# Kernel tuning notes

Measured on AMD Instinct MI355X. Metric: run time of the kernel, lower is better.

The kernel has to match this reference:

```python
"""Hybrid bidirectional encoder trunk: DEPTH macaron layers with three parallel token mixers.

Per layer:
  x = x + 0.5 * SwiGLU_1(RMSNorm(x))
  h = RMSNorm(x);  z = h @ W_in  (single combined projection, columns partitioned among all head groups)
  A: differential attention (4 heads, two softmax maps per head, learned lambda, ALiBi, per-head subln)
  B: windowed GQA (8 q heads / 2 kv heads, |t-s|<=128, banded 128-blocks, per-head sink logit, ALiBi)
  C: multi-head latent attention (low-rank q and kv compression, decoupled shared rotary key)
  each branch -> D_MODEL via its own projection, merged by per-channel sigmoid gates from h, summed,
  then one output projection; x = x + merged
  x = x + 0.5 * SwiGLU_2(RMSNorm(x))
Final RMSNorm.
Input x: (BATCH, SEQ, D_MODEL) float32. Output: (BATCH, SEQ, D_MODEL).
"""
import math
import jax, jax.numpy as jnp
from jax import lax

D_MODEL = 1024
BATCH = 2
SEQ = 8192
DEPTH = 4

A_HEADS = 4
A_QK_DIM = 64
A_V_DIM = 2 * A_QK_DIM
B_Q_HEADS = 8
B_KV_HEADS = 2
B_HEAD_DIM = 64
WINDOW = 128
BAND_BLOCK = 128
C_HEADS = 4
C_Q_RANK = 384
C_KV_RANK = 256
C_NOPE_DIM = 128
C_ROPE_DIM = 64
C_V_DIM = 128
ROPE_THETA = 10000.0
Q_BLOCK = 128
MIX_WIDTH = 512
N_BRANCH = 3
D_FF = 2816
EPS = 1e-6
NEG_INF = -1e30

A_QK_COLS = A_HEADS * 2 * A_QK_DIM
A_V_COLS = A_HEADS * A_V_DIM
B_Q_COLS = B_Q_HEADS * B_HEAD_DIM
B_KV_COLS = B_KV_HEADS * B_HEAD_DIM
IN_SPLIT_SIZES = (A_QK_COLS, A_QK_COLS, A_V_COLS, B_Q_COLS, B_KV_COLS, B_KV_COLS, C_Q_RANK, C_KV_RANK, C_ROPE_DIM)
IN_COLS = sum(IN_SPLIT_SIZES)


def rms_norm(x, g):
    x32 = x.astype(jnp.float32)
    y = x32 * lax.rsqrt(jnp.mean(x32 * x32, axis=-1, keepdims=True) + EPS) * g.astype(jnp.float32)
    return y.astype(x.dtype)


def swiglu(h, w13, w2):
    a, g = jnp.split(h @ w13, 2, axis=-1)
    return (jax.nn.silu(a) * g) @ w2


def alibi_slopes(n):
    return 2.0 ** (-8.0 * jnp.arange(1, n + 1, dtype=jnp.float32) / n)


def rope(x, cos, sin):
    x1, x2 = jnp.split(x, 2, axis=-1)
    c = cos[None, :, None, :].astype(x.dtype)
    s = sin[None, :, None, :].astype(x.dtype)
    return jnp.concatenate([x1 * c - x2 * s, x1 * s + x2 * c], axis=-1)


def _split_cols(z):
    outs, off = [], 0
    for size in IN_SPLIT_SIZES:
        outs.append(z[..., off:off + size])
        off += size
    return outs


def _query_blocks(t):
    b, s = t.shape[:2]
    return jnp.moveaxis(t.reshape((b, s // Q_BLOCK, Q_BLOCK) + t.shape[2:]), 1, 0)


def _from_blocks(t):
    t = jnp.moveaxis(t, 0, 1)
    return t.reshape((t.shape[0], t.shape[1] * t.shape[2]) + t.shape[3:])


def diff_attention(q, k, v, lam, lam_init, subln_g, slopes):
    b, s_len = q.shape[:2]
    scale = A_QK_DIM ** -0.5
    key_pos = jnp.arange(s_len, dtype=jnp.float32)

    def block(args):
        qb, start = args
        sc = jnp.einsum('bqhmd,bkhmd->bhmqk', qb, k).astype(jnp.float32) * scale
        qpos = start + jnp.arange(Q_BLOCK, dtype=jnp.float32)
        dist = jnp.abs(qpos[:, None] - key_pos[None, :])
        sc = sc - slopes[None, :, None, None, None] * dist
        p = jax.nn.softmax(sc, axis=-1).astype(v.dtype)
        o = jnp.einsum('bhmqk,bkhe->bqhme', p, v)
        return (o[..., 0, :] - lam * o[..., 1, :]).astype(v.dtype)

    starts = jnp.arange(s_len // Q_BLOCK, dtype=jnp.float32) * Q_BLOCK
    o = _from_blocks(lax.map(block, (_query_blocks(q), starts)))
    o = rms_norm(o, subln_g) * (1.0 - lam_init)
    return o.reshape(b, s_len, A_HEADS * A_V_DIM)


def window_gqa(q, k, v, sinks, slopes):
    b, s_len = q.shape[:2]
    nb = s_len // BAND_BLOCK
    g = B_Q_HEADS // B_KV_HEADS
    qb = q.reshape(b, nb, BAND_BLOCK, B_KV_HEADS, g, B_HEAD_DIM)

    def band(t):
        tp = jnp.pad(t, ((0, 0), (BAND_BLOCK, BAND_BLOCK), (0, 0), (0, 0)))
        tp = tp.reshape(b, nb + 2, BAND_BLOCK, B_KV_HEADS, B_HEAD_DIM)
        return jnp.concatenate([tp[:, :-2], tp[:, 1:-1], tp[:, 2:]], axis=2)

    kb, vb = band(k), band(v)
    sc = jnp.einsum('bnqhgd,bnkhd->bnhgqk', qb, kb).astype(jnp.float32) * (B_HEAD_DIM ** -0.5)
    qi = jnp.arange(BAND_BLOCK)
    kj = jnp.arange(3 * BAND_BLOCK) - BAND_BLOCK
    rel = kj[None, :] - qi[:, None]
    kpos = jnp.arange(nb)[:, None] * BAND_BLOCK + kj[None, :]
    valid = (jnp.abs(rel) <= WINDOW)[None] & ((kpos >= 0) & (kpos < s_len))[:, None, :]
    bias = -slopes.reshape(B_KV_HEADS, g)[:, :, None, None] * jnp.abs(rel).astype(jnp.float32)
    sc = jnp.where(valid[None, :, None, None], sc + bias, NEG_INF)
    sink = jnp.broadcast_to(sinks.astype(jnp.float32).reshape(B_KV_HEADS, g)[None, None, :, :, None, None], sc.shape[:-1] + (1,))
    p = jax.nn.softmax(jnp.concatenate([sc, sink], axis=-1), axis=-1)[..., :-1].astype(v.dtype)
    o = jnp.einsum('bnhgqk,bnkhd->bnqhgd', p, vb)
    return o.reshape(b, s_len, B_Q_HEADS * B_HEAD_DIM)


def mla(c_q, c_kv, k_rope, q_norm_g, w_uq, kv_norm_g, w_ukv, cos, sin):
    b, s_len = c_q.shape[:2]
    q = jnp.einsum('bsr,rhe->bshe', rms_norm(c_q, q_norm_g), w_uq)
    q_nope, q_pe = q[..., :C_NOPE_DIM], rope(q[..., C_NOPE_DIM:], cos, sin)
    kv = jnp.einsum('bsr,rhe->bshe', rms_norm(c_kv, kv_norm_g), w_ukv)
    k_nope, v = kv[..., :C_NOPE_DIM], kv[..., C_NOPE_DIM:]
    k_pe = rope(k_rope[:, :, None, :], cos, sin)[:, :, 0, :]
    scale = (C_NOPE_DIM + C_ROPE_DIM) ** -0.5

    def block(args):
        qn, qp = args
        sc = (jnp.einsum('bqhd,bkhd->bhqk', qn, k_nope) + jnp.einsum('bqhd,bkd->bhqk', qp, k_pe)).astype(jnp.float32) * scale
        p = jax.nn.softmax(sc, axis=-1).astype(v.dtype)
        return jnp.einsum('bhqk,bkhd->bqhd', p, v)

    o = _from_blocks(lax.map(block, (_query_blocks(q_nope), _query_blocks(q_pe))))
    return o.reshape(b, s_len, C_HEADS * C_V_DIM)


def setup_inputs(seed: int = 0) -> dict:
    key = jax.random.key(seed)
    ks = jax.random.split(key, 24)

    def nrm(k, shape, scale):
        return jax.random.normal(k, shape, jnp.float32) * scale

    def gain(k, shape):
        return 1.0 + 0.05 * jax.random.normal(k, shape, jnp.float32)

    L, D, F = DEPTH, D_MODEL, D_FF
    return {
        "x": nrm(ks[0], (BATCH, SEQ, D), 1.0),
        "ffn1_norm": gain(ks[1], (L, D)),
        "ffn1_w13": nrm(ks[2], (L, D, 2 * F), D ** -0.5),
        "ffn1_w2": nrm(ks[3], (L, F, D), F ** -0.5),
        "mix_norm": gain(ks[4], (L, D)),
        "w_in": nrm(ks[5], (L, D, IN_COLS), D ** -0.5),
        "w_gate": nrm(ks[6], (L, D, N_BRANCH * D), D ** -0.5),
        "b_gate": nrm(ks[7], (L, N_BRANCH * D), 0.01),
        "a_lambda": nrm(ks[8], (L, 4, A_QK_DIM), 0.1),
        "a_subln": gain(ks[9], (L, A_V_DIM)),
        "b_sinks": nrm(ks[10], (L, B_Q_HEADS), 0.5),
        "c_q_norm": gain(ks[11], (L, C_Q_RANK)),
        "c_w_uq": nrm(ks[12], (L, C_Q_RANK, C_HEADS, C_NOPE_DIM + C_ROPE_DIM), C_Q_RANK ** -0.5),
        "c_kv_norm": gain(ks[13], (L, C_KV_RANK)),
        "c_w_ukv": nrm(ks[14], (L, C_KV_RANK, C_HEADS, C_NOPE_DIM + C_V_DIM), C_KV_RANK ** -0.5),
        "w_branch": nrm(ks[15], (L, N_BRANCH, MIX_WIDTH, D), MIX_WIDTH ** -0.5),
        "w_out": nrm(ks[16], (L, D, D), D ** -0.5),
        "ffn2_norm": gain(ks[17], (L, D)),
        "ffn2_w13": nrm(ks[18], (L, D, 2 * F), D ** -0.5),
        "ffn2_w2": nrm(ks[19], (L, F, D), F ** -0.5),
        "final_norm": gain(ks[20], (D,)),
    }


def reference(x, ffn1_norm, ffn1_w13, ffn1_w2, mix_norm, w_in, w_gate, b_gate, a_lambda, a_subln, b_sinks, c_q_norm, c_w_uq, c_kv_norm, c_w_ukv, w_branch, w_out, ffn2_norm, ffn2_w13, ffn2_w2, final_norm):
    b, s_len, _ = x.shape
    pos = jnp.arange(s_len, dtype=jnp.float32)
    inv_freq = ROPE_THETA ** (-jnp.arange(0, C_ROPE_DIM, 2, dtype=jnp.float32) / C_ROPE_DIM)
    ang = pos[:, None] * inv_freq[None, :]
    cos, sin = jnp.cos(ang), jnp.sin(ang)
    slopes_a = alibi_slopes(A_HEADS)
    slopes_b = alibi_slopes(B_Q_HEADS)

    for l in range(DEPTH):
        x = x + 0.5 * swiglu(rms_norm(x, ffn1_norm[l]), ffn1_w13[l], ffn1_w2[l])

        h = rms_norm(x, mix_norm[l])
        aq, ak, av, bq, bk, bv, cq, ckv, ckr = _split_cols(h @ w_in[l])

        lam_init = 0.8 - 0.6 * math.exp(-0.3 * l)
        lp = a_lambda[l].astype(jnp.float32)
        lam = jnp.exp(jnp.sum(lp[0] * lp[1])) - jnp.exp(jnp.sum(lp[2] * lp[3])) + lam_init
        oa = diff_attention(aq.reshape(b, s_len, A_HEADS, 2, A_QK_DIM),
                            ak.reshape(b, s_len, A_HEADS, 2, A_QK_DIM),
                            av.reshape(b, s_len, A_HEADS, A_V_DIM),
                            lam, lam_init, a_subln[l], slopes_a)
        ob = window_gqa(bq.reshape(b, s_len, B_Q_HEADS, B_HEAD_DIM),
                        bk.reshape(b, s_len, B_KV_HEADS, B_HEAD_DIM),
                        bv.reshape(b, s_len, B_KV_HEADS, B_HEAD_DIM),
                        b_sinks[l], slopes_b)
        oc = mla(cq, ckv, ckr, c_q_norm[l], c_w_uq[l], c_kv_norm[l], c_w_ukv[l], cos, sin)

        branches = jnp.stack([oa, ob, oc], axis=2)
        proj = jnp.einsum('bsnw,nwd->bsnd', branches, w_branch[l])
        gates = jax.nn.sigmoid(h @ w_gate[l] + b_gate[l]).reshape(b, s_len, N_BRANCH, D_MODEL)
        x = x + jnp.sum(gates * proj, axis=2) @ w_out[l]

        x = x + 0.5 * swiglu(rms_norm(x, ffn2_norm[l]), ffn2_w13[l], ffn2_w2[l])

    return rms_norm(x, final_norm)
```

## Files before the change

### kernel.hip

```cpp
#include <hip/hip_runtime.h>
#include <hip/hip_cooperative_groups.h>
#include <cstdio>
#include <cstdint>
namespace cg = cooperative_groups;

#define LAS __attribute__((address_space(3)))
#define GAS __attribute__((address_space(1)))
typedef unsigned short bf16_t;
typedef short bf16x8 __attribute__((ext_vector_type(8)));
typedef short s16x4 __attribute__((ext_vector_type(4)));
typedef float f32x4 __attribute__((ext_vector_type(4)));
typedef float f32x16 __attribute__((ext_vector_type(16)));
typedef unsigned u32x4 __attribute__((ext_vector_type(4)));
typedef unsigned u32x2 __attribute__((ext_vector_type(2)));

constexpr int M_TOK = 16384, SEQ = 8192, DM = 1024, FF = 2816, DEPTH = 4;
constexpr int ZC = 3072;
constexpr int Z_AQ = 0, Z_AK = 512, Z_AV = 1024, Z_BQ = 1536, Z_BK = 2048, Z_BV = 2176, Z_CQ = 2304, Z_CKV = 2688, Z_CKR = 2944;
constexpr float EPS = 1e-6f;
constexpr float LOG2E = 1.4426950408889634f;

constexpr size_t MiB = 1u << 20;
constexpr size_t WS_W13A = 0, WS_W2A = 11 * MiB, WS_W13B = 33 * MiB / 2, WS_W2B = 55 * MiB / 2, WS_WIG = 33 * MiB, WS_WUQ = 45 * MiB,
                 WS_WUKV = 46 * MiB, WS_WB = 47 * MiB, WS_WO = 50 * MiB;
constexpr size_t WS_BAR = 54 * MiB, BAR_BYTES = 65536;
constexpr size_t WS_XB = 56 * MiB, WS_SSQ = 88 * MiB, WS_SSQZ = 89 * MiB, WS_ROPE = 91 * MiB;
constexpr size_t WS_R0 = 96 * MiB;
constexpr size_t WS_G = 192 * MiB, WS_QC = 288 * MiB, WS_KC = 312 * MiB, WS_VC = 336 * MiB, WS_O3 = 352 * MiB, WS_SCR = 400 * MiB, WS_END = 432 * MiB;

typedef float f32x2_t __attribute__((ext_vector_type(2)));
typedef __bf16 bf16x2_t __attribute__((ext_vector_type(2)));
__device__ __forceinline__ unsigned cvt_pk_bf16(float lo, float hi) { f32x2_t v = {lo, hi}; bf16x2_t b = __builtin_convertvector(v, bf16x2_t); return __builtin_bit_cast(unsigned, b); }
__device__ __forceinline__ int lane_id() { int r; asm volatile("v_mbcnt_lo_u32_b32 %0, -1, 0\n\tv_mbcnt_hi_u32_b32 %0, -1, %0" : "=v"(r)); return r; }
__device__ __forceinline__ float uni(float x) { return __int_as_float(__builtin_amdgcn_readfirstlane(__float_as_int(x))); }
__device__ __forceinline__ float bf16_lo(unsigned w) { return __uint_as_float(w << 16); }
__device__ __forceinline__ float bf16_hi(unsigned w) { return __uint_as_float(w & 0xffff0000u); }
__device__ __forceinline__ float fast_rsq(float x) { return __builtin_amdgcn_rsqf(x); }
__device__ __forceinline__ float sum4(f32x4 a) { return (a.x + a.y) + (a.z + a.w); }
__device__ __forceinline__ float dot4(f32x4 a) { return (a.x * a.x + a.y * a.y) + (a.z * a.z + a.w * a.w); }

namespace pg8 {
constexpr int BM = 256, BK = 64, HALF = 128, HTB = HALF * BK * 2, STAGE_BYTES = 8 * HTB, NXCD = 8, WGM = 8;
__host__ __device__ __forceinline__ int lds_byte(int r, int c) { const int st = (r >> 4) * 2 + (c >> 5), rr = r & 15, cc = c & 31, ob = rr * 64 + cc * 2; return st * 1024 + (ob ^ (((ob >> 9) & 1) << 5)); }
__host__ __device__ __forceinline__ void stage_rc(int b, int& R, int& C) { const int st = b / 1024, sb = b % 1024, swz = sb ^ (((sb >> 9) & 1) << 5); R = (st >> 1) * 16 + swz / 64; C = (st & 1) * 32 + (swz % 64) / 2; }
__host__ __device__ __forceinline__ int perm32(int rho) { const int n = rho >> 4, i = rho & 15; return 8 * (i >> 2) + 4 * n + (i & 3); }

struct Unit { int pm, pn; };
struct Gemm { const bf16_t* A; const bf16_t* Bt; int M, N, K, lda, a_pn_shift, a_pn_stride; };

struct StaticOrder {
    int nM, nN, nwg, G, c;
    __device__ void init(int M, int N, int G_, int c_) { nM = M / BM; nN = N / BM; nwg = nM * nN; G = G_; c = c_; }
    __device__ bool next(int i, Unit& u) const {
        const long L = (long)i * G + c; if (L >= nwg) return false;
        int wgid = (int)L; { const int q = nwg / NXCD, r = nwg % NXCD, xcd = wgid % NXCD, off = wgid / NXCD; wgid = (xcd < r ? xcd * (q + 1) : r * (q + 1) + (xcd - r) * q) + off; }
        const int nig = WGM * nN, gid = wgid / nig, fm = gid * WGM, gsz = (nM - fm) < WGM ? (nM - fm) : WGM;
        u.pm = fm + ((wgid % nig) % gsz); u.pn = (wgid % nig) / gsz; return true;
    }
};
struct BranchOrder {
    StaticOrder so;
    __device__ void init(int G_, int c_) { so.init(M_TOK, DM, G_, c_); }
    __device__ bool next(int i, Unit& u) const { const int j = i / 3, n = i - 3 * j; Unit b; if (!so.next(j, b)) return false; u.pm = b.pm; u.pn = n * 4 + b.pn; return true; }
};

template <class Epi, class Sched>
__device__ __forceinline__ void gemm_phase(LAS unsigned char* lds, const Gemm g, const Sched& S, const Epi& E, int wave_) {
    int tid = wave_ * 64 + lane_id(); asm volatile("" : "+v"(tid));
    const int wid = __builtin_amdgcn_readfirstlane(tid >> 6), lane = tid & 63, wr = wid >> 2, wc = wid & 3, fr = lane & 15, fq = lane >> 4;
    const int K = g.K, nt = K / BK, lda = g.lda;
    const bf16_t* gA = g.A; const bf16_t* gB = g.Bt; asm volatile("" : "+s"(gA), "+s"(gB));
    unsigned voffA[2], voffB[2];
#pragma unroll
    for (int i = 0; i < 2; ++i) { int R, C; stage_rc(tid * 16 + i * 8192, R, C); const int Rb = Epi::PERM ? ((R & ~31) + perm32(R & 31)) : R;
        voffA[i] = (unsigned)(R * lda + C) * 2u; voffB[i] = (unsigned)(Rb * K + C) * 2u; }
    const size_t kstep = (size_t)(BK * 2);
    const size_t hstepA = (size_t)HALF * lda * 2, hstepB = (size_t)HALF * K * 2;
    const size_t tstepA = 2 * hstepA, tstepB = 2 * hstepB;
    const unsigned ldsw = (unsigned)wid * 1024u;
    const int aoff = lds_byte(wr * 64 + fr, fq * 8), boff = lds_byte(wc * 32 + fr, fq * 8);
#define PG8_SA(b, h) (((b) * 2 + (h)) * HTB)
#define PG8_SB(b, h) ((4 + (b) * 2 + (h)) * HTB)
#define PG8_STAGE(bufoff, gbase, voff) do { _Pragma("unroll") for (int _i = 0; _i < 2; ++_i) \
        __builtin_amdgcn_global_load_lds((const unsigned*)((const char*)(gbase) + (voff)[_i]), (LAS unsigned*)(lds + (bufoff) + ldsw + _i * 8192), 16, 0, 0); } while (0)
#define PG8_LDA(dst, b, h) do { _Pragma("unroll") for (int m = 0; m < 4; ++m) _Pragma("unroll") for (int k = 0; k < 2; ++k) dst[m][k] = *(const LAS bf16x8*)(lds + PG8_SA(b, h) + aoff + m * 2048 + k * 1024); } while (0)
#define PG8_LDB(dst, b, h) do { _Pragma("unroll") for (int n = 0; n < 2; ++n) _Pragma("unroll") for (int k = 0; k < 2; ++k) dst[n][k] = *(const LAS bf16x8*)(lds + PG8_SB(b, h) + boff + n * 2048 + k * 1024); } while (0)
#define PG8_MMA(ai, bj, At, Bt) do { __builtin_amdgcn_s_setprio(1); _Pragma("unroll") for (int m = 0; m < 4; ++m) _Pragma("unroll") for (int n = 0; n < 2; ++n) _Pragma("unroll") for (int k = 0; k < 2; ++k) \
        acc[ai][bj][m][n] = __builtin_amdgcn_mfma_f32_16x16x32_bf16(Bt[n][k], At[m][k], acc[ai][bj][m][n], 0, 0, 0); __builtin_amdgcn_s_setprio(0); } while (0)
#define PG8_WAIT_V(n) asm volatile("s_waitcnt vmcnt(" #n ")" ::: "memory")
#define PG8_WAIT_L(n) asm volatile("s_waitcnt lgkmcnt(" #n ")" ::: "memory")
#define PG8_BAR __builtin_amdgcn_s_barrier()
#define PG8_SCHED __builtin_amdgcn_sched_barrier(0)
#define PG8_APTR(u) ((const char*)gA + (size_t)(u).pm * tstepA + (size_t)((u).pn >> g.a_pn_shift) * (size_t)g.a_pn_stride)
    Unit cur, nxt; int ui = 0;
    if (!S.next(0, cur)) return;
    f32x4 acc[2][2][4][2];
#pragma unroll
    for (int a = 0; a < 2; ++a)
#pragma unroll
        for (int b = 0; b < 2; ++b)
#pragma unroll
            for (int m = 0; m < 4; ++m)
#pragma unroll
                for (int n = 0; n < 2; ++n) acc[a][b][m][n] = (f32x4){0.f, 0.f, 0.f, 0.f};
    bf16x8 At[4][2], B0[2][2], B1[2][2];
    const char* cA = PG8_APTR(cur); const char* cB = (const char*)gB + (size_t)cur.pn * tstepB;
    PG8_STAGE(PG8_SB(0, 0), cB, voffB); PG8_STAGE(PG8_SB(0, 1), cB + hstepB, voffB); PG8_STAGE(PG8_SA(0, 0), cA, voffA); PG8_STAGE(PG8_SA(0, 1), cA + hstepA, voffA);
    if (wr == 1) PG8_BAR;
    PG8_WAIT_V(2); PG8_BAR;
    PG8_STAGE(PG8_SB(1, 0), cB + kstep, voffB); PG8_STAGE(PG8_SA(1, 0), cA + kstep, voffA); PG8_STAGE(PG8_SB(1, 1), cB + hstepB + kstep, voffB);
    PG8_WAIT_V(6); PG8_BAR;
    for (;;) {
        const bool has_next = S.next(ui + 1, nxt);
        const char* nA = has_next ? PG8_APTR(nxt) : cA; const char* nB = has_next ? (const char*)gB + (size_t)nxt.pn * tstepB : cB;
        for (int t = 0; t < nt; t += 2) {
            const bool last = (t == nt - 2);
            const char* a1 = cA + (size_t)(t + 1) * kstep;
            const char* a2 = last ? nA : cA + (size_t)(t + 2) * kstep; const char* b2 = last ? nB : cB + (size_t)(t + 2) * kstep;
            const char* a3 = a2 + kstep; const char* b3 = b2 + kstep;
            PG8_LDB(B0, 0, 0); PG8_LDB(B1, 0, 1); PG8_SCHED; PG8_LDA(At, 0, 0); PG8_STAGE(PG8_SA(1, 1), a1 + hstepA, voffA);
            PG8_WAIT_V(8); PG8_WAIT_L(0); PG8_BAR; PG8_MMA(0, 0, At, B0); PG8_MMA(0, 1, At, B1); PG8_BAR; PG8_SCHED;
            PG8_LDA(At, 0, 1); PG8_STAGE(PG8_SB(0, 0), b2, voffB); PG8_STAGE(PG8_SB(0, 1), b2 + hstepB, voffB); PG8_STAGE(PG8_SA(0, 0), a2, voffA);
            PG8_WAIT_V(8); PG8_WAIT_L(0); PG8_BAR; PG8_MMA(1, 0, At, B0); PG8_MMA(1, 1, At, B1); PG8_BAR; PG8_SCHED;
            PG8_LDB(B0, 1, 0); PG8_LDB(B1, 1, 1); PG8_SCHED; PG8_LDA(At, 1, 0); PG8_STAGE(PG8_SA(0, 1), a2 + hstepA, voffA);
            PG8_WAIT_V(8); PG8_WAIT_L(0); PG8_BAR; PG8_MMA(0, 0, At, B0); PG8_MMA(0, 1, At, B1); PG8_BAR; PG8_SCHED;
            PG8_LDA(At, 1, 1); PG8_STAGE(PG8_SB(1, 0), b3, voffB); PG8_STAGE(PG8_SB(1, 1), b3 + hstepB, voffB); PG8_STAGE(PG8_SA(1, 0), a3, voffA);
            PG8_WAIT_V(8); PG8_WAIT_L(0); PG8_BAR; PG8_MMA(1, 0, At, B0); PG8_MMA(1, 1, At, B1); PG8_BAR; PG8_SCHED;
        }
        if (wr == 0) PG8_BAR;
        E(acc, cur, wr, wc, fr, fq);
        if (!has_next) break;
#pragma unroll
        for (int a = 0; a < 2; ++a)
#pragma unroll
            for (int b = 0; b < 2; ++b)
#pragma unroll
                for (int m = 0; m < 4; ++m)
#pragma unroll
                    for (int n = 0; n < 2; ++n) acc[a][b][m][n] = (f32x4){0.f, 0.f, 0.f, 0.f};
        cur = nxt; cA = nA; cB = nB; ++ui;
        if (wr == 1) PG8_BAR;
    }
    PG8_WAIT_V(0);
    PG8_BAR;
#undef PG8_SA
#undef PG8_SB
#undef PG8_STAGE
#undef PG8_LDA
#undef PG8_LDB
#undef PG8_MMA
#undef PG8_WAIT_V
#undef PG8_WAIT_L
#undef PG8_BAR
#undef PG8_SCHED
#undef PG8_APTR
}
}

typedef f32x4 Acc[2][2][4][2];
__device__ __forceinline__ float rinv_sum(const float* p, int n4, float invn) {
    float s = 0.f;
#pragma unroll
    for (int i = 0; i < 5; ++i) if (i < n4) s += sum4(*(const f32x4*)(p + 4 * i));
    return fast_rsq(s * invn + EPS);
}
__device__ __forceinline__ float silu_mul(float a, float g) { return a * __builtin_amdgcn_rcpf(1.f + __builtin_amdgcn_exp2f(-a * LOG2E)) * g; }
__device__ __forceinline__ float sigmoidf(float a) { return __builtin_amdgcn_rcpf(1.f + __builtin_amdgcn_exp2f(-a * LOG2E)); }
__device__ __forceinline__ u32x4 pack8(f32x4 v0, f32x4 v1) { u32x4 w; w.x = cvt_pk_bf16(v0[0], v0[1]); w.y = cvt_pk_bf16(v0[2], v0[3]); w.z = cvt_pk_bf16(v1[0], v1[1]); w.w = cvt_pk_bf16(v1[2], v1[3]); return w; }

struct EpiSwiGLU {
    static constexpr bool PERM = true;
    bf16_t* H; const float* ssq;
    __device__ __forceinline__ void operator()(const Acc& acc, const pg8::Unit& u, int wr, int wc, int fr, int fq) const {
        const int row0 = u.pm * 256 + wr * 64 + fr, col0 = u.pn * 128 + wc * 32 + 8 * fq;
#pragma unroll
        for (int ai = 0; ai < 2; ++ai)
#pragma unroll
            for (int m = 0; m < 4; ++m) { const int row = row0 + ai * 128 + m * 16; const float r = rinv_sum(ssq + (size_t)row * 16, 4, 1.f / DM);
                f32x4 h0, h1;
#pragma unroll
                for (int j = 0; j < 4; ++j) { h0[j] = silu_mul(acc[ai][0][m][0][j] * r, acc[ai][1][m][0][j] * r); h1[j] = silu_mul(acc[ai][0][m][1][j] * r, acc[ai][1][m][1][j] * r); }
                *(u32x4*)(H + (size_t)row * FF + col0) = pack8(h0, h1); asm volatile("" ::: "memory"); }
    }
};
struct EpiResid {
    static constexpr bool PERM = false;
    float* x; bf16_t* xb; float* ssq; float coef;
    __device__ __forceinline__ void operator()(const Acc& acc, const pg8::Unit& u, int wr, int wc, int fr, int fq) const {
        const int row0 = u.pm * 256 + wr * 64 + fr, col0 = u.pn * 256 + wc * 32 + 4 * fq;
#pragma unroll
        for (int ai = 0; ai < 2; ++ai) {
            f32x4 xv[4][2][2];
#pragma unroll
            for (int m = 0; m < 4; ++m)
#pragma unroll
                for (int bj = 0; bj < 2; ++bj)
#pragma unroll
                    for (int n = 0; n < 2; ++n) xv[m][bj][n] = *(const f32x4*)(x + (size_t)(row0 + ai * 128 + m * 16) * DM + col0 + bj * 128 + n * 16);
#pragma unroll
            for (int m = 0; m < 4; ++m) { const int row = row0 + ai * 128 + m * 16; float s = 0.f;
#pragma unroll
                for (int bj = 0; bj < 2; ++bj)
#pragma unroll
                    for (int n = 0; n < 2; ++n) { const size_t off = (size_t)row * DM + col0 + bj * 128 + n * 16;
                        const f32x4 v = xv[m][bj][n] + acc[ai][bj][m][n] * coef;
                        *(f32x4*)(x + off) = v; s += dot4(v);
                        u32x2 w; w.x = cvt_pk_bf16(v[0], v[1]); w.y = cvt_pk_bf16(v[2], v[3]); *(u32x2*)(xb + off) = w; }
                s += __shfl_xor(s, 16); s += __shfl_xor(s, 32);
                if (fq == 0) ssq[(size_t)row * 16 + u.pn * 4 + wc] = s; }
            asm volatile("" ::: "memory"); }
    }
};
struct EpiInProj {
    static constexpr bool PERM = true;
    bf16_t* Z; bf16_t* Gt; bf16_t* KC; const float* ssq; float* ssqz; const float* bgate; const float* ropeC; const float* ropeS;
    __device__ __forceinline__ void operator()(const Acc& acc, const pg8::Unit& u, int wr, int wc, int fr, int fq) const {
        const int row0 = u.pm * 256 + wr * 64 + fr, cw = wc * 32 + 8 * fq;
        if (u.pn < 12) {
#pragma unroll
            for (int ai = 0; ai < 2; ++ai)
#pragma unroll
                for (int m = 0; m < 4; ++m) { const int row = row0 + ai * 128 + m * 16; const float r = rinv_sum(ssq + (size_t)row * 16, 4, 1.f / DM);
#pragma unroll
                    for (int bj = 0; bj < 2; ++bj) { f32x4 v0 = acc[ai][bj][m][0] * r, v1 = acc[ai][bj][m][1] * r;
                        if (u.pn >= 9) { float s = dot4(v0) + dot4(v1); s += __shfl_xor(s, 16); s += __shfl_xor(s, 32);
                            if (fq == 0) ssqz[(size_t)row * 24 + (u.pn - 9) * 8 + bj * 4 + wc] = s; }
                        if (u.pn == 11 && bj == 1 && wc < 2) {
                            const int pos = row & (SEQ - 1), j0 = 16 * wc + 4 * fq;
                            const f32x4 c = *(const f32x4*)(ropeC + pos * 32 + j0), s = *(const f32x4*)(ropeS + pos * 32 + j0);
                            f32x4 o0, o1;
                            o0[0] = v0[0] * c[0] - v0[1] * s[0]; o0[1] = v0[0] * s[0] + v0[1] * c[0]; o0[2] = v0[2] * c[1] - v0[3] * s[1]; o0[3] = v0[2] * s[1] + v0[3] * c[1];
                            o1[0] = v1[0] * c[2] - v1[1] * s[2]; o1[1] = v1[0] * s[2] + v1[1] * c[2]; o1[2] = v1[2] * c[3] - v1[3] * s[3]; o1[3] = v1[2] * s[3] + v1[3] * c[3];
                            const u32x4 w = pack8(o0, o1);
#pragma unroll
                            for (int h = 0; h < 4; ++h) *(u32x4*)(KC + (size_t)row * 768 + h * 192 + 128 + cw) = w;
                        }
                        *(u32x4*)(Z + (size_t)row * ZC + u.pn * 256 + bj * 128 + cw) = pack8(v0, v1); } asm volatile("" ::: "memory"); }
        } else {
            const int gc0 = (u.pn - 12) * 256 + cw;
#pragma unroll
            for (int bj = 0; bj < 2; ++bj) { const f32x4 b0 = *(const f32x4*)(bgate + gc0 + bj * 128), b1 = *(const f32x4*)(bgate + gc0 + bj * 128 + 4);
#pragma unroll
                for (int ai = 0; ai < 2; ++ai)
#pragma unroll
                    for (int m = 0; m < 4; ++m) { const int row = row0 + ai * 128 + m * 16; const float r = rinv_sum(ssq + (size_t)row * 16, 4, 1.f / DM);
                        f32x4 v0 = acc[ai][bj][m][0] * r + b0, v1 = acc[ai][bj][m][1] * r + b1;
#pragma unroll
                        for (int j = 0; j < 4; ++j) { v0[j] = sigmoidf(v0[j]); v1[j] = sigmoidf(v1[j]); }
                        *(u32x4*)(Gt + (size_t)row * 3072 + gc0 + bj * 128) = pack8(v0, v1); asm volatile("" ::: "memory"); } }
        }
    }
};
struct EpiUQ {
    static constexpr bool PERM = true;
    bf16_t* QC; const float* ssqz; const float* ropeC; const float* ropeS;
    __device__ __forceinline__ void operator()(const Acc& acc, const pg8::Unit& u, int wr, int wc, int fr, int fq) const {
        const int row0 = u.pm * 256 + wr * 64 + fr;
#pragma unroll
        for (int ai = 0; ai < 2; ++ai)
#pragma unroll
            for (int m = 0; m < 4; ++m) { const int row = row0 + ai * 128 + m * 16; const float r = rinv_sum(ssqz + (size_t)row * 24, 3, 1.f / 384.f);
#pragma unroll
                for (int bj = 0; bj < 2; ++bj) { const int c = u.pn * 256 + bj * 128 + wc * 32 + 8 * fq; const int e = c % 192;
                    f32x4 v0 = acc[ai][bj][m][0] * r, v1 = acc[ai][bj][m][1] * r;
                    if (e >= 128) { const int pos = row & (SEQ - 1), j0 = (e - 128) >> 1;
                        const f32x4 cc = *(const f32x4*)(ropeC + pos * 32 + j0), s = *(const f32x4*)(ropeS + pos * 32 + j0);
                        f32x4 o0, o1;
                        o0[0] = v0[0] * cc[0] - v0[1] * s[0]; o0[1] = v0[0] * s[0] + v0[1] * cc[0]; o0[2] = v0[2] * cc[1] - v0[3] * s[1]; o0[3] = v0[2] * s[1] + v0[3] * cc[1];
                        o1[0] = v1[0] * cc[2] - v1[1] * s[2]; o1[1] = v1[0] * s[2] + v1[1] * cc[2]; o1[2] = v1[2] * cc[3] - v1[3] * s[3]; o1[3] = v1[2] * s[3] + v1[3] * cc[3];
                        v0 = o0; v1 = o1; }
                    *(u32x4*)(QC + (size_t)row * 768 + c) = pack8(v0, v1); } asm volatile("" ::: "memory"); }
    }
};
struct EpiUKV {
    static constexpr bool PERM = true;
    bf16_t* KC; bf16_t* VC; const float* ssqz;
    __device__ __forceinline__ void operator()(const Acc& acc, const pg8::Unit& u, int wr, int wc, int fr, int fq) const {
        const int row0 = u.pm * 256 + wr * 64 + fr, cw = wc * 32 + 8 * fq, h = u.pn;
#pragma unroll
        for (int ai = 0; ai < 2; ++ai)
#pragma unroll
            for (int m = 0; m < 4; ++m) { const int row = row0 + ai * 128 + m * 16; const float r = rinv_sum(ssqz + (size_t)row * 24 + 12, 2, 1.f / 256.f);
                *(u32x4*)(KC + (size_t)row * 768 + h * 192 + cw) = pack8(acc[ai][0][m][0] * r, acc[ai][0][m][1] * r);
                *(u32x4*)(VC + (size_t)row * 512 + h * 128 + cw) = pack8(acc[ai][1][m][0] * r, acc[ai][1][m][1] * r); asm volatile("" ::: "memory"); }
    }
};
struct EpiGateAcc {
    static constexpr bool PERM = false;
    const bf16_t* Gt; float* mg; bf16_t* MB;
    __device__ __forceinline__ void operator()(const Acc& acc, const pg8::Unit& u, int wr, int wc, int fr, int fq) const {
        const int nb = u.pn >> 2, pno = u.pn & 3;
        const int row0 = u.pm * 256 + wr * 64 + fr, col0 = pno * 256 + wc * 32 + 4 * fq;
#pragma unroll
        for (int ai = 0; ai < 2; ++ai)
#pragma unroll
            for (int m = 0; m < 4; ++m) { const int row = row0 + ai * 128 + m * 16;
#pragma unroll
                for (int bj = 0; bj < 2; ++bj)
#pragma unroll
                    for (int n = 0; n < 2; ++n) { const int col = col0 + bj * 128 + n * 16; const size_t off = (size_t)row * DM + col;
                        const u32x2 gw = *(const u32x2*)(Gt + (size_t)row * 3072 + nb * 1024 + col);
                        f32x4 v = acc[ai][bj][m][n]; v[0] *= bf16_lo(gw.x); v[1] *= bf16_hi(gw.x); v[2] *= bf16_lo(gw.y); v[3] *= bf16_hi(gw.y);
                        if (nb > 0) v += *(const f32x4*)(mg + off);
                        if (nb < 2) *(f32x4*)(mg + off) = v;
                        else { u32x2 w; w.x = cvt_pk_bf16(v[0], v[1]); w.y = cvt_pk_bf16(v[2], v[3]); *(u32x2*)(MB + off) = w; } } asm volatile("" ::: "memory"); }
    }
};

#ifdef A_SIMPLE
#define ATT_A_BODY att::attn_body_simple<64, 128, 1, ZC, ZC, ZC>
#else
#define ATT_A_BODY att::attn_body<64, 128, 1, 2, ZC, ZC, ZC>
#endif
namespace att {
#define SBAR() __builtin_amdgcn_sched_barrier(0)
__device__ __forceinline__ int crow(int r, int hi) { return (r & 3) + 8 * (r >> 2) + 4 * hi; }
template <int DQK> __device__ __forceinline__ int kswz(int row, int colB) { return row * (DQK * 2) + (colB ^ (((row >> 1) & 7) << 4)); }
template <int DV> __device__ __forceinline__ int v_st(int k, int c) { constexpr int NCB = DV / 32; const int kk = (k & ~0xC) | ((k & 4) << 1) | ((k & 8) >> 1); return ((kk >> 3) * NCB + (c >> 5)) * 512 + ((kk & 7) * 32 + (c & 31)) * 2; }
__device__ __forceinline__ int v_rd_base(int lane) { return ((lane & 3) << 3) | (((lane >> 2) & 3) << 6) | (((lane >> 4) & 1) << 5) | (((lane >> 5) & 1) << 8); }
template <int DV> constexpr int v_rd_off(int d0, int ks, int half) { return d0 * 512 + ks * (2 * (DV / 32) * 512) + half * ((DV / 32) * 512); }
template <int OFF> __device__ __forceinline__ s16x4 tr_read(int vb) { s16x4 r; asm volatile("ds_read_b64_tr_b16 %0, %1 offset:%2" : "=&v"(r) : "v"(vb), "i"(OFF) : "memory"); return r; }

__device__ __forceinline__ void partialSM(f32x16& p0, f32x16& p1, float& m_reg, float& mn, float& alpha, float C, float thr) {
    float pmax = p0[0];
#pragma unroll
    for (int r = 1; r < 16; ++r) pmax = fmaxf(pmax, p0[r]);
#pragma unroll
    for (int r = 0; r < 16; ++r) pmax = fmaxf(pmax, p1[r]);
    { auto rr = __builtin_amdgcn_permlane32_swap(__float_as_uint(pmax), __float_as_uint(pmax), false, false); pmax = fmaxf(__uint_as_float(rr[0]), __uint_as_float(rr[1])); }
    if (__builtin_expect(__all(pmax - m_reg <= thr), 1)) { mn = m_reg; alpha = 1.f; }
    else { mn = fmaxf(m_reg, pmax); alpha = __builtin_amdgcn_exp2f((m_reg - mn) * C); m_reg = mn; }
    const float mnC = mn < -1e29f ? 0.f : -mn * C;
#pragma unroll
    for (int r = 0; r < 16; ++r) p0[r] = fmaf(p0[r], C, mnC);
#pragma unroll
    for (int r = 0; r < 16; ++r) p1[r] = fmaf(p1[r], C, mnC);
#pragma unroll
    for (int r = 0; r < 16; ++r) p0[r] = __builtin_amdgcn_exp2f(p0[r]);
}
__device__ __forceinline__ void finishSM(f32x16& p0, f32x16& p1, float alpha, float& l_reg, bf16x8& pa0, bf16x8& pa1, bf16x8& pa2, bf16x8& pa3) {
#pragma unroll
    for (int r = 0; r < 16; ++r) p1[r] = __builtin_amdgcn_exp2f(p1[r]);
    float ps = 0;
#pragma unroll
    for (int r = 0; r < 16; ++r) ps += p0[r];
#pragma unroll
    for (int r = 0; r < 16; ++r) ps += p1[r];
    { auto rr = __builtin_amdgcn_permlane32_swap(__float_as_uint(ps), __float_as_uint(ps), false, false); ps = __uint_as_float(rr[0]) + __uint_as_float(rr[1]); }
    l_reg = l_reg * alpha + ps;
#define PK4(P, BASE, OUT) do { unsigned a0 = cvt_pk_bf16(P[BASE + 0], P[BASE + 1]), a1 = cvt_pk_bf16(P[BASE + 2], P[BASE + 3]);   \
    unsigned b0 = cvt_pk_bf16(P[BASE + 4], P[BASE + 5]), b1 = cvt_pk_bf16(P[BASE + 6], P[BASE + 7]);                              \
    auto r0 = __builtin_amdgcn_permlane32_swap(a0, b0, false, false); auto r1 = __builtin_amdgcn_permlane32_swap(a1, b1, false, false); \
    u32x4 w = {r0[0], r1[0], r0[1], r1[1]}; OUT = *reinterpret_cast<bf16x8*>(&w); } while (0)
    PK4(p0, 0, pa0); PK4(p0, 8, pa1); PK4(p1, 0, pa2); PK4(p1, 8, pa3);
#undef PK4
}
template <int DQK, int MODE, int NQR = DQK / 16> __device__ __forceinline__ void qkt(f32x16& p0, f32x16& p1, LAS const char* Ks, const bf16x8* qr, int r32, int hi, float dq, float sl, LAS const char* qlds = nullptr) {
    p0 = f32x16{}; p1 = f32x16{};
    if (NQR < DQK / 16) asm volatile("" : "+v"(qlds));
    const int x_ = ((r32 >> 1) & 7) << 4; int kb[4];
#pragma unroll
    for (int j = 0; j < 4; ++j) kb[j] = r32 * (DQK * 2) + ((j * 32 + hi * 16) ^ x_);
#pragma unroll
    for (int d0 = 0; d0 < DQK / 16; ++d0) {
        bf16x8 qf; if (d0 < NQR) qf = qr[d0 < NQR ? d0 : 0]; else qf = *(LAS const bf16x8*)(qlds + (d0 - NQR) * 1024);
        const bf16x8 b0 = *(LAS const bf16x8*)(Ks + kb[d0 & 3] + (d0 >> 2) * 128);
        const bf16x8 b1 = *(LAS const bf16x8*)(Ks + kb[d0 & 3] + (d0 >> 2) * 128 + 32 * (DQK * 2));
        p0 = __builtin_amdgcn_mfma_f32_32x32x16_bf16(b0, qf, p0, 0, 0, 0);
        p1 = __builtin_amdgcn_mfma_f32_32x32x16_bf16(b1, qf, p1, 0, 0, 0); }
    if (MODE != 0) {
#pragma unroll
        for (int r = 0; r < 16; ++r) { const float c = (float)((r & 3) + 8 * (r >> 2)); const float d0 = fabsf(dq - c), d1 = fabsf(dq - 32.f - c);
            if (MODE == 1) { p0[r] = fmaf(-sl, d0, p0[r]); p1[r] = fmaf(-sl, d1, p1[r]); }
            else { p0[r] = d0 > 128.f ? -1e30f : fmaf(-sl, d0, p0[r]); p1[r] = d1 > 128.f ? -1e30f : fmaf(-sl, d1, p1[r]); } }
    }
}
template <int D0, int DV> __device__ __forceinline__ void pv_one(f32x16& od, int vb, bf16x8 pa0, bf16x8 pa1, bf16x8 pa2, bf16x8 pa3) {
    const s16x4 l0 = tr_read<v_rd_off<DV>(D0, 0, 0)>(vb), h0 = tr_read<v_rd_off<DV>(D0, 0, 1)>(vb), l1 = tr_read<v_rd_off<DV>(D0, 1, 0)>(vb), h1 = tr_read<v_rd_off<DV>(D0, 1, 1)>(vb);
    const s16x4 l2 = tr_read<v_rd_off<DV>(D0, 2, 0)>(vb), h2 = tr_read<v_rd_off<DV>(D0, 2, 1)>(vb), l3 = tr_read<v_rd_off<DV>(D0, 3, 0)>(vb), h3 = tr_read<v_rd_off<DV>(D0, 3, 1)>(vb);
    asm volatile("s_waitcnt lgkmcnt(0)" ::: "memory"); SBAR();
#define PK(L, H) (bf16x8){L[0], L[1], L[2], L[3], H[0], H[1], H[2], H[3]}
    od = __builtin_amdgcn_mfma_f32_32x32x16_bf16(pa0, PK(l0, h0), od, 0, 0, 0);
    od = __builtin_amdgcn_mfma_f32_32x32x16_bf16(pa1, PK(l1, h1), od, 0, 0, 0);
    od = __builtin_amdgcn_mfma_f32_32x32x16_bf16(pa2, PK(l2, h2), od, 0, 0, 0);
    od = __builtin_amdgcn_mfma_f32_32x32x16_bf16(pa3, PK(l3, h3), od, 0, 0, 0);
#undef PK
}
template <int DV> __device__ __forceinline__ void pv_all(f32x16* o, int vb, bf16x8 pa0, bf16x8 pa1, bf16x8 pa2, bf16x8 pa3) {
    pv_one<0, DV>(o[0], vb, pa0, pa1, pa2, pa3); pv_one<1, DV>(o[1], vb, pa0, pa1, pa2, pa3);
    if constexpr (DV == 128) { pv_one<2, DV>(o[2], vb, pa0, pa1, pa2, pa3); pv_one<3, DV>(o[3], vb, pa0, pa1, pa2, pa3); }
}

template <int DQK, int DV, int MODE, int SD, int LDQ, int LDK, int LDV, int NQL = 0, class Epi>
__device__ __forceinline__ void attn_body(const bf16_t* __restrict__ Qb, const bf16_t* __restrict__ Kh, const bf16_t* __restrict__ Vh, int kstart, int NT, int qpos0,
                                          float scale, float slope, float sinkl2, LAS char* lds, const Epi& epi, int wave_) {
    asm volatile("" : "+s"(Qb), "+s"(Kh), "+s"(Vh));
    constexpr int SHM_V = 64 * DV * 2, SHM_K = 64 * DQK * 2, NQ = DQK / 16, NO = DV / 32;
    constexpr int KCH = DQK / 8, NKC = 64 * KCH / 512, VCH = DV / 8, NVC = 64 * VCH / 512;
    int tid = wave_ * 64 + lane_id(); asm volatile("" : "+v"(tid));
    const int wid = tid >> 6, lane = tid & 63, r32 = lane & 31, hi = lane >> 5;
    LAS char* V_lds = lds; LAS char* K_lds = lds + 2 * SHM_V;
    LAS float* wsf = (LAS float*)(lds + 2 * SHM_V + 2 * SHM_K) + wid * 64; LAS float* li_l = wsf; LAS float* al_l = wsf + 32;
    const float C = scale * LOG2E, thr = 8.f / scale, sl = slope / scale;
    const float dq0 = (float)(qpos0 + wid * 32 + r32 - kstart - 4 * hi);
    constexpr int NQR = NQ - NQL;
    LAS char* qlds = lds + 2 * SHM_V + 2 * SHM_K + 2048 + wid * (NQL * 1024) + lane * 16;
    float m_reg = -1e30f, l_reg = 0; f32x16 o[NO]; bf16x8 qr[NQR > 0 ? NQR : 1];
#pragma unroll
    for (int d = 0; d < NO; ++d) o[d] = f32x16{};
    const GAS bf16_t* Qw = (const GAS bf16_t*)Qb + (size_t)(wid * 32 + r32) * LDQ + hi * 8;
#pragma unroll
    for (int d0 = 0; d0 < NQ; ++d0) { const bf16x8 qv = *(const GAS bf16x8*)(Qw + d0 * 16); if (d0 < NQR) qr[d0 < NQR ? d0 : 0] = qv; else *(LAS bf16x8*)(qlds + (d0 - NQR) * 1024) = qv; }
    int koff[NKC], kst[NKC], voff[NVC], vst[NVC];
#pragma unroll
    for (int i = 0; i < NKC; ++i) { const int c = tid + 512 * i, row = c / KCH, c8 = c % KCH; koff[i] = row * LDK + c8 * 8; kst[i] = kswz<DQK>(row, c8 * 16); }
#pragma unroll
    for (int i = 0; i < NVC; ++i) { const int c = tid + 512 * i, row = c / VCH, c8 = c % VCH; voff[i] = row * LDV + c8 * 8; vst[i] = v_st<DV>(row, c8 * 8); }
    const int vb0 = (int)(unsigned)(size_t)V_lds + v_rd_base(lane);
    struct { bf16x8 k[NKC]; bf16x8 v[NVC]; } sr_[SD];
    const GAS bf16_t* Kp = (const GAS bf16_t*)Kh + (size_t)kstart * LDK; const GAS bf16_t* Vp = (const GAS bf16_t*)Vh + (size_t)kstart * LDV;
#define SLOAD(i, k0) do { if constexpr (NQL > 0) { int t_ = tid; asm volatile("" : "+v"(t_)); \
      _Pragma("unroll") for (int _c = 0; _c < NVC; ++_c) { const int c_ = t_ + 512 * _c; sr_[i].v[_c] = *(const GAS bf16x8*)(Vp + (size_t)((k0) + c_ / VCH) * LDV + (c_ % VCH) * 8); } \
      _Pragma("unroll") for (int _c = 0; _c < NKC; ++_c) { const int c_ = t_ + 512 * _c; sr_[i].k[_c] = *(const GAS bf16x8*)(Kp + (size_t)((k0) + c_ / KCH) * LDK + (c_ % KCH) * 8); } } else { \
    _Pragma("unroll") for (int _c = 0; _c < NVC; ++_c) sr_[i].v[_c] = *(const GAS bf16x8*)(Vp + (size_t)(k0) * LDV + voff[_c]); \
    _Pragma("unroll") for (int _c = 0; _c < NKC; ++_c) sr_[i].k[_c] = *(const GAS bf16x8*)(Kp + (size_t)(k0) * LDK + koff[_c]); } } while (0)
#define SWRITE(b, i) do { if constexpr (NQL > 0) { int t_ = tid; asm volatile("" : "+v"(t_)); \
      _Pragma("unroll") for (int _c = 0; _c < NVC; ++_c) { const int c_ = t_ + 512 * _c; *(LAS bf16x8*)(V_lds + (b) * SHM_V + v_st<DV>(c_ / VCH, (c_ % VCH) * 8)) = sr_[i].v[_c]; } \
      _Pragma("unroll") for (int _c = 0; _c < NKC; ++_c) { const int c_ = t_ + 512 * _c; *(LAS bf16x8*)(K_lds + (b) * SHM_K + kswz<DQK>(c_ / KCH, (c_ % KCH) * 16)) = sr_[i].k[_c]; } } else { \
    _Pragma("unroll") for (int _c = 0; _c < NVC; ++_c) *(LAS bf16x8*)(V_lds + (b) * SHM_V + vst[_c]) = sr_[i].v[_c]; \
    _Pragma("unroll") for (int _c = 0; _c < NKC; ++_c) *(LAS bf16x8*)(K_lds + (b) * SHM_K + kst[_c]) = sr_[i].k[_c]; } } while (0)
#define RESC(a) do { if (__any((a) < 1.f)) { if (hi == 0) al_l[r32] = (a); asm volatile("s_waitcnt lgkmcnt(0)" ::: "memory"); \
    _Pragma("unroll") for (int d = 0; d < NO; ++d) _Pragma("unroll") for (int r = 0; r < 16; ++r) o[d][r] *= al_l[crow(r, hi)]; } } while (0)
    f32x16 pA0, pA1, pB0, pB1; float mnA, mnB, alA, alB; bf16x8 pa0, pa1, pa2, pa3;
    constexpr int SE = 0, SO = SD - 1;
    __syncthreads();
    SLOAD(SE, 0); asm volatile("s_waitcnt vmcnt(0)" ::: "memory"); SWRITE(0, SE); __syncthreads();
    qkt<DQK, MODE, NQR>(pA0, pA1, K_lds, qr, r32, hi, dq0, sl, qlds); partialSM(pA0, pA1, m_reg, mnA, alA, C, thr);
    SLOAD(SO, 64); if constexpr (SD == 2) { if (2 < NT) SLOAD(SE, 128); }
    SWRITE(1, SO); __syncthreads();
    for (int j = 1; j + 1 < NT; j += 2) {
        SBAR(); qkt<DQK, MODE, NQR>(pB0, pB1, K_lds + SHM_K, qr, r32, hi, dq0 - 64.f * (float)j, sl, qlds);
        finishSM(pA0, pA1, alA, l_reg, pa0, pa1, pa2, pa3); SBAR();
        SLOAD(SO, (j + SD) * 64); SBAR();
        pv_all<DV>(o, vb0, pa0, pa1, pa2, pa3); partialSM(pB0, pB1, m_reg, mnB, alB, C, thr);
        __syncthreads(); SWRITE(0, SE);
        RESC(alB); __syncthreads();
        SBAR(); qkt<DQK, MODE, NQR>(pA0, pA1, K_lds, qr, r32, hi, dq0 - 64.f * (float)(j + 1), sl, qlds);
        finishSM(pB0, pB1, alB, l_reg, pa0, pa1, pa2, pa3); SBAR();
        if (SD == 1 || j + 3 < NT) SLOAD(SE, (j + 1 + SD) * 64); SBAR();
        pv_all<DV>(o, vb0 + SHM_V, pa0, pa1, pa2, pa3); partialSM(pA0, pA1, m_reg, mnA, alA, C, thr);
        __syncthreads(); SWRITE(1, SO);
        RESC(alA); __syncthreads();
    }
    SBAR(); qkt<DQK, MODE, NQR>(pB0, pB1, K_lds + SHM_K, qr, r32, hi, dq0 - 64.f * (float)(NT - 1), sl, qlds);
    finishSM(pA0, pA1, alA, l_reg, pa0, pa1, pa2, pa3); SBAR();
    pv_all<DV>(o, vb0, pa0, pa1, pa2, pa3); partialSM(pB0, pB1, m_reg, mnB, alB, C, thr);
    __syncthreads(); RESC(alB);
    finishSM(pB0, pB1, alB, l_reg, pa0, pa1, pa2, pa3); SBAR();
    pv_all<DV>(o, vb0 + SHM_V, pa0, pa1, pa2, pa3);
    if (MODE == 2) l_reg += __builtin_amdgcn_exp2f(sinkl2 - m_reg * C);
    if (hi == 0) li_l[r32] = l_reg; asm volatile("s_waitcnt lgkmcnt(0)" ::: "memory");
    float rli[16];
#pragma unroll
    for (int r = 0; r < 16; ++r) rli[r] = __builtin_amdgcn_rcpf(li_l[crow(r, hi)]);
    epi(o, rli, wid, r32, hi);
#undef SLOAD
#undef SWRITE
#undef RESC
}

template <int DQK, int DV, int MODE, int LDQ, int LDK, int LDV, class Epi>
__device__ __forceinline__ void attn_body_simple(const bf16_t* __restrict__ Qb, const bf16_t* __restrict__ Kh, const bf16_t* __restrict__ Vh, int kstart, int NT, int qpos0,
                                                 float scale, float slope, float sinkl2, LAS char* lds, const Epi& epi, int wave_) {
    asm volatile("" : "+s"(Qb), "+s"(Kh), "+s"(Vh));
    constexpr int SHM_V = 64 * DV * 2, SHM_K = 64 * DQK * 2, NQ = DQK / 16, NO = DV / 32;
    constexpr int KCH = DQK / 8, NKC = 64 * KCH / 512, VCH = DV / 8, NVC = 64 * VCH / 512;
    int tid = wave_ * 64 + lane_id(); asm volatile("" : "+v"(tid));
    const int wid = tid >> 6, lane = tid & 63, r32 = lane & 31, hi = lane >> 5;
    LAS char* V_lds = lds; LAS char* K_lds = lds + 3 * SHM_V;
    LAS float* wsf = (LAS float*)(lds + 3 * SHM_V + 3 * SHM_K) + wid * 64; LAS float* li_l = wsf; LAS float* al_l = wsf + 32;
    const float C = scale * LOG2E, thr = 8.f / scale, sl = slope / scale;
    const float dq0 = (float)(qpos0 + wid * 32 + r32 - kstart - 4 * hi);
    float m_reg = -1e30f, l_reg = 0; f32x16 o[NO]; bf16x8 qr[NQ];
#pragma unroll
    for (int d = 0; d < NO; ++d) o[d] = f32x16{};
    const GAS bf16_t* Qw = (const GAS bf16_t*)Qb + (size_t)(wid * 32 + r32) * LDQ + hi * 8;
#pragma unroll
    for (int d0 = 0; d0 < NQ; ++d0) qr[d0] = *(const GAS bf16x8*)(Qw + d0 * 16);
    const int vb0 = (int)(unsigned)(size_t)V_lds + v_rd_base(lane);
    bf16x8 sk[NKC], sv[NVC];
    const GAS bf16_t* Kp = (const GAS bf16_t*)Kh + (size_t)kstart * LDK; const GAS bf16_t* Vp = (const GAS bf16_t*)Vh + (size_t)kstart * LDV;
#define S1LOAD(k0) do { _Pragma("unroll") for (int _c = 0; _c < NVC; ++_c) { const int c_ = tid + 512 * _c; sv[_c] = *(const GAS bf16x8*)(Vp + (size_t)((k0) + c_ / VCH) * LDV + (c_ % VCH) * 8); } \
    _Pragma("unroll") for (int _c = 0; _c < NKC; ++_c) { const int c_ = tid + 512 * _c; sk[_c] = *(const GAS bf16x8*)(Kp + (size_t)((k0) + c_ / KCH) * LDK + (c_ % KCH) * 8); } } while (0)
#define S1WRITE(b) do { _Pragma("unroll") for (int _c = 0; _c < NVC; ++_c) { const int c_ = tid + 512 * _c; *(LAS bf16x8*)(V_lds + (b) * SHM_V + v_st<DV>(c_ / VCH, (c_ % VCH) * 8)) = sv[_c]; } \
    _Pragma("unroll") for (int _c = 0; _c < NKC; ++_c) { const int c_ = tid + 512 * _c; *(LAS bf16x8*)(K_lds + (b) * SHM_K + kswz<DQK>(c_ / KCH, (c_ % KCH) * 16)) = sk[_c]; } } while (0)
    __syncthreads();
    S1LOAD(0); S1WRITE(0); S1LOAD(64); S1WRITE(1);
    if (2 < NT) S1LOAD(128);
    int slot = 0;
    for (int j = 0; j < NT; ++j) {
        __syncthreads();
        { const int wslot = slot == 0 ? 2 : slot - 1;
          if (j + 2 < NT) { S1WRITE(wslot); if (j + 3 < NT) S1LOAD((j + 3) * 64); } }
        f32x16 p0, p1; float mn, al; bf16x8 pa0, pa1, pa2, pa3;
        qkt<DQK, MODE>(p0, p1, K_lds + slot * SHM_K, qr, r32, hi, dq0 - 64.f * (float)j, sl);
        partialSM(p0, p1, m_reg, mn, al, C, thr);
        finishSM(p0, p1, al, l_reg, pa0, pa1, pa2, pa3);
        if (__any(al < 1.f)) { if (hi == 0) al_l[r32] = al; asm volatile("s_waitcnt lgkmcnt(0)" ::: "memory");
#pragma unroll
            for (int d = 0; d < NO; ++d)
#pragma unroll
                for (int r = 0; r < 16; ++r) o[d][r] *= al_l[crow(r, hi)]; }
        SBAR();
        pv_all<DV>(o, vb0 + slot * SHM_V, pa0, pa1, pa2, pa3);
        slot = slot == 2 ? 0 : slot + 1;
    }
#undef S1LOAD
#undef S1WRITE
    if (MODE == 2) l_reg += __builtin_amdgcn_exp2f(sinkl2 - m_reg * C);
    if (hi == 0) li_l[r32] = l_reg; asm volatile("s_waitcnt lgkmcnt(0)" ::: "memory");
    float rli[16];
#pragma unroll
    for (int r = 0; r < 16; ++r) rli[r] = __builtin_amdgcn_rcpf(li_l[crow(r, hi)]);
    epi(o, rli, wid, r32, hi);
}

template <int NO> struct EpiStoreBf16 {
    bf16_t* O; int ldo;
    __device__ __forceinline__ void operator()(const f32x16* o, const float* rli, int wid, int r32, int hi) const {
        bf16_t* Ob = O; asm volatile("" : "+s"(Ob));
#pragma unroll
        for (int r = 0; r < 16; ++r) { GAS bf16_t* p = (GAS bf16_t*)Ob + (size_t)(wid * 32 + crow(r, hi)) * ldo + r32;
#pragma unroll
            for (int d0 = 0; d0 < NO; ++d0) p[d0 * 32] = (bf16_t)(cvt_pk_bf16(o[d0][r] * rli[r], 0.f) & 0xffffu); }
    }
};
struct EpiDiff0 {
    float* scr;
    __device__ __forceinline__ void operator()(const f32x16* o, const float* rli, int wid, int r32, int hi) const {
        float* sb = scr; asm volatile("" : "+s"(sb));
        int t_ = wid * 64 + hi * 32 + r32; GAS f32x4* p = (GAS f32x4*)(sb + t_ * 64);
#pragma unroll
        for (int d0 = 0; d0 < 4; ++d0)
#pragma unroll
            for (int q = 0; q < 4; ++q) { f32x4 v;
#pragma unroll
                for (int i = 0; i < 4; ++i) v[i] = o[d0][4 * q + i] * rli[4 * q + i];
                p[d0 * 4 + q] = v; }
    }
};
struct EpiDiff1 {
    const float* scr; bf16_t* O; int ldo; const float* g; float lam, oscale;
    __device__ __forceinline__ void operator()(const f32x16* o, const float* rli, int wid, int r32, int hi) const {
        const float* sb = scr; bf16_t* Ob = O; asm volatile("" : "+s"(sb), "+s"(Ob));
        int t_ = wid * 64 + hi * 32 + r32; const GAS f32x4* p = (const GAS f32x4*)(sb + t_ * 64); float gv[4];
#pragma unroll
        for (int d0 = 0; d0 < 4; ++d0) gv[d0] = g[d0 * 32 + r32] * oscale;
#pragma unroll
        for (int q = 0; q < 4; ++q) { f32x4 t[4];
#pragma unroll
            for (int d0 = 0; d0 < 4; ++d0) t[d0] = p[d0 * 4 + q];
#pragma unroll
            for (int i = 0; i < 4; ++i) { const int r = 4 * q + i; float s = 0.f;
#pragma unroll
                for (int d0 = 0; d0 < 4; ++d0) { t[d0][i] -= lam * (o[d0][r] * rli[r]); s += t[d0][i] * t[d0][i]; }
                s += __shfl_xor(s, 1); s += __shfl_xor(s, 2); s += __shfl_xor(s, 4); s += __shfl_xor(s, 8); s += __shfl_xor(s, 16);
                const float rn = fast_rsq(s * (1.f / 128.f) + EPS);
                GAS bf16_t* qp = (GAS bf16_t*)Ob + (size_t)(wid * 32 + crow(r, hi)) * ldo + r32;
#pragma unroll
                for (int d0 = 0; d0 < 4; ++d0) qp[d0 * 32] = (bf16_t)(cvt_pk_bf16(t[d0][i] * rn * gv[d0], 0.f) & 0xffffu); }
            asm volatile("" ::: "memory"); }
    }
};
}

__device__ __forceinline__ float wave_sum(float v) {
#pragma unroll
    for (int o = 1; o < 64; o <<= 1) v += __shfl_xor(v, o);
    return v;
}
template <int MODE> __device__ __forceinline__ int src_col(int n) {
    if (MODE == 1) { const int t = n >> 8, j = n & 255; return j < 128 ? t * 128 + j : FF + t * 128 + (j - 128); }
    if (MODE == 2) { if (n < Z_CKR) return n; if (n < 3008) { const int e = n - Z_CKR; return Z_CKR + (e >> 1) + 32 * (e & 1); } return -1; }
    if (MODE == 3) { const int h = n / 192, e = n - h * 192; if (e < 128) return n; const int e2 = e - 128; return h * 192 + 128 + (e2 >> 1) + 32 * (e2 & 1); }
    return n;
}
template <int MODE> __device__ __forceinline__ void tr_item(const float* __restrict__ W, int K, int Nsrc, const float* __restrict__ gain, bf16_t* WT, int nblk, LAS float* scr, int item, int lane) {
    const int kb = item / nblk, nb = item - kb * nblk, k0 = 64 * kb, n0 = 32 * nb;
    const int sc0 = src_col<MODE>(n0), sc31 = src_col<MODE>(n0 + 31);
    if (sc0 >= 0 && sc31 == sc0 + 31 && (sc0 & 3) == 0) {
        const int row8 = lane >> 3, n4 = (lane & 7) * 4;
#pragma unroll
        for (int i = 0; i < 8; ++i) { const int kk = 8 * i + row8; f32x4 v = *(const f32x4*)(W + (size_t)(k0 + kk) * Nsrc + sc0 + n4);
            if (gain) v = v * gain[k0 + kk];
            LAS float* d = scr + kk * 33 + n4; d[0] = v[0]; d[1] = v[1]; d[2] = v[2]; d[3] = v[3]; }
    } else {
        const int sc = src_col<MODE>(n0 + (lane & 31));
#pragma unroll
        for (int i = 0; i < 32; ++i) { const int kk = 2 * i + (lane >> 5); float v = 0.f;
            if (sc >= 0) { v = W[(size_t)(k0 + kk) * Nsrc + sc]; if (gain) v *= gain[k0 + kk]; }
            scr[kk * 33 + (lane & 31)] = v; }
    }
    asm volatile("s_waitcnt lgkmcnt(0)" ::: "memory");
    const int c = lane & 7;
#pragma unroll
    for (int j = 0; j < 4; ++j) { const int n = (lane >> 3) + 8 * j; const LAS float* s = scr + (8 * c) * 33 + n;
        u32x4 o; o.x = cvt_pk_bf16(s[0 * 33], s[1 * 33]); o.y = cvt_pk_bf16(s[2 * 33], s[3 * 33]); o.z = cvt_pk_bf16(s[4 * 33], s[5 * 33]); o.w = cvt_pk_bf16(s[6 * 33], s[7 * 33]);
        *(u32x4*)(WT + (size_t)(n0 + n) * K + k0 + 8 * c) = o; }
    asm volatile("s_waitcnt lgkmcnt(0)" ::: "memory");
}

struct Args { const float* in[21]; float* out; unsigned char* ws; int ph_lo, ph_hi; };
enum { I_X = 0, I_F1N, I_F1W13, I_F1W2, I_MIXN, I_WIN, I_WGATE, I_BGATE, I_ALAM, I_ASUB, I_BSINK, I_CQN, I_CWUQ, I_CKVN, I_CWUKV, I_WBR, I_WOUT, I_F2N, I_F2W13, I_F2W2, I_FINN };

constexpr int LDS_BYTES = 155648;

struct TrDesc { const float* W; const float* gain; bf16_t* WT; int K, Nsrc, nblk, mode, r; };
__device__ __forceinline__ int src_col_rt(int mode, int n) { return mode == 1 ? src_col<1>(n) : mode == 2 ? src_col<2>(n) : mode == 3 ? src_col<3>(n) : n; }
__device__ __forceinline__ bool tr_decode(const Args& a, int l, unsigned char* ws, int it, TrDesc& d) {
    constexpr int I_W13 = (DM / 64) * (2 * FF / 32), I_W2 = (FF / 64) * (DM / 32), I_IN = (DM / 64) * (3072 / 32), I_GT = I_IN,
                  I_UQ = (384 / 64) * (768 / 32), I_UKV = (256 / 64) * (1024 / 32), I_BR = (512 / 64) * (1024 / 32), I_OUT = (DM / 64) * (DM / 32);
    constexpr int NITEMS = 2 * I_W13 + 2 * I_W2 + I_IN + I_GT + I_UQ + I_UKV + 3 * I_BR + I_OUT;
    if (it >= NITEMS) return false;
    int r = it;
#define TR_SET(W_, K_, NS_, G_, WT_, NB_, M_) do { d.W = (W_); d.K = (K_); d.Nsrc = (NS_); d.gain = (G_); d.WT = (WT_); d.nblk = (NB_); d.mode = (M_); d.r = r; return true; } while (0)
    if (r < I_W13) TR_SET(a.in[I_F1W13] + (size_t)l * DM * 2 * FF, DM, 2 * FF, a.in[I_F1N] + l * DM, (bf16_t*)(ws + WS_W13A), 2 * FF / 32, 1); r -= I_W13;
    if (r < I_W13) TR_SET(a.in[I_F2W13] + (size_t)l * DM * 2 * FF, DM, 2 * FF, a.in[I_F2N] + l * DM, (bf16_t*)(ws + WS_W13B), 2 * FF / 32, 1); r -= I_W13;
    if (r < I_W2) TR_SET(a.in[I_F1W2] + (size_t)l * FF * DM, FF, DM, nullptr, (bf16_t*)(ws + WS_W2A), DM / 32, 0); r -= I_W2;
    if (r < I_W2) TR_SET(a.in[I_F2W2] + (size_t)l * FF * DM, FF, DM, nullptr, (bf16_t*)(ws + WS_W2B), DM / 32, 0); r -= I_W2;
    if (r < I_IN) TR_SET(a.in[I_WIN] + (size_t)l * DM * 3008, DM, 3008, a.in[I_MIXN] + l * DM, (bf16_t*)(ws + WS_WIG), 3072 / 32, 2); r -= I_IN;
    if (r < I_GT) TR_SET(a.in[I_WGATE] + (size_t)l * DM * 3072, DM, 3072, a.in[I_MIXN] + l * DM, (bf16_t*)(ws + WS_WIG) + (size_t)3072 * DM, 3072 / 32, 0); r -= I_GT;
    if (r < I_UQ) TR_SET(a.in[I_CWUQ] + (size_t)l * 384 * 768, 384, 768, a.in[I_CQN] + l * 384, (bf16_t*)(ws + WS_WUQ), 768 / 32, 3); r -= I_UQ;
    if (r < I_UKV) TR_SET(a.in[I_CWUKV] + (size_t)l * 256 * 1024, 256, 1024, a.in[I_CKVN] + l * 256, (bf16_t*)(ws + WS_WUKV), 1024 / 32, 0); r -= I_UKV;
    if (r < 3 * I_BR) { const int n = r / I_BR; r -= n * I_BR; TR_SET(a.in[I_WBR] + ((size_t)l * 3 + n) * 512 * 1024, 512, 1024, nullptr, (bf16_t*)(ws + WS_WB) + (size_t)n * 1024 * 512, 1024 / 32, 0); } r -= 3 * I_BR;
    TR_SET(a.in[I_WOUT] + (size_t)l * DM * DM, DM, DM, nullptr, (bf16_t*)(ws + WS_WO), DM / 32, 0);
#undef TR_SET
}
__device__ __forceinline__ bool tr_load(const TrDesc& d, int lane, f32x4 (&v)[8]) {
    const int kb = d.r / d.nblk, nb = d.r - kb * d.nblk, k0 = 64 * kb, n0 = 32 * nb;
    const int sc0 = src_col_rt(d.mode, n0), sc31 = src_col_rt(d.mode, n0 + 31);
    const bool vec = sc0 >= 0 && sc31 == sc0 + 31 && (sc0 & 3) == 0;
    if (vec) { const int row8 = lane >> 3, n4 = (lane & 7) * 4;
#pragma unroll
        for (int i = 0; i < 8; ++i) { const int kk = 8 * i + row8; v[i] = *(const f32x4*)(d.W + (size_t)(k0 + kk) * d.Nsrc + sc0 + n4); } }
    return vec;
}
__device__ __forceinline__ void tr_finish(const TrDesc& d, bool vec, int lane, const f32x4 (&v)[8], LAS float* scr) {
    const int kb = d.r / d.nblk, nb = d.r - kb * d.nblk, k0 = 64 * kb, n0 = 32 * nb;
    if (vec) { const int row8 = lane >> 3, n4 = (lane & 7) * 4;
#pragma unroll
        for (int i = 0; i < 8; ++i) { const int kk = 8 * i + row8; const f32x4 x = d.gain ? v[i] * d.gain[k0 + kk] : v[i]; LAS float* p = scr + kk * 33 + n4; p[0] = x[0]; p[1] = x[1]; p[2] = x[2]; p[3] = x[3]; }
    } else { const int sc = src_col_rt(d.mode, n0 + (lane & 31));
#pragma unroll 8
        for (int i = 0; i < 32; ++i) { const int kk = 2 * i + (lane >> 5); float x = 0.f;
            if (sc >= 0) { x = d.W[(size_t)(k0 + kk) * d.Nsrc + sc]; if (d.gain) x *= d.gain[k0 + kk]; }
            scr[kk * 33 + (lane & 31)] = x; } }
    asm volatile("s_waitcnt lgkmcnt(0)" ::: "memory");
    const int c = lane & 7;
#pragma unroll
    for (int j = 0; j < 4; ++j) { const int n = (lane >> 3) + 8 * j; const LAS float* s = scr + (8 * c) * 33 + n;
        u32x4 o; o.x = cvt_pk_bf16(s[0 * 33], s[1 * 33]); o.y = cvt_pk_bf16(s[2 * 33], s[3 * 33]); o.z = cvt_pk_bf16(s[4 * 33], s[5 * 33]); o.w = cvt_pk_bf16(s[6 * 33], s[7 * 33]);
        *(u32x4*)(d.WT + (size_t)(n0 + n) * d.K + k0 + 8 * c) = o; }
    asm volatile("s_waitcnt lgkmcnt(0)" ::: "memory");
}
__device__ __forceinline__ void convert_layer(const Args& a, int l, LAS unsigned char* lds, int gw, int NGW, int wave) {
    int lane = lane_id(); asm volatile("" : "+v"(lane));
    LAS float* scr0 = (LAS float*)(lds + wave * 17408); LAS float* scr1 = scr0 + 64 * 33 + 32;
    unsigned char* ws = a.ws; asm volatile("" : "+s"(ws));
    for (int it = gw; ; it += 2 * NGW) {
        TrDesc d0, d1; f32x4 v0[8], v1[8];
        if (!tr_decode(a, l, ws, it, d0)) break;
        const bool has1 = tr_decode(a, l, ws, it + NGW, d1);
        const bool vec0 = tr_load(d0, lane, v0);
        bool vec1 = false; if (has1) vec1 = tr_load(d1, lane, v1);
        tr_finish(d0, vec0, lane, v0, scr0);
        if (has1) tr_finish(d1, vec1, lane, v1, scr1);
    }
}

#define XB_TMO      128
#define XB_XCNT(j)  (256  + 64 * (j))
#define XB_XSUB(j)  (1280 + 64 * (j))
#define XB_XGEN(j)  (2304 + 64 * (j))
#define XB_TOP      3328
#define XB_TOPGEN   3392
#define XCD_BAR_WORDS 3456
#define XB_SPIN_CAP (1u << 18)

__device__ __forceinline__ unsigned xb_ld(unsigned* p)              { return __hip_atomic_load(p, __ATOMIC_RELAXED, __HIP_MEMORY_SCOPE_AGENT); }
__device__ __forceinline__ unsigned xb_add(unsigned* p, unsigned v) { return __hip_atomic_fetch_add(p, v, __ATOMIC_RELAXED, __HIP_MEMORY_SCOPE_AGENT); }
__device__ __forceinline__ unsigned xb_xcc_id() { return (unsigned)__builtin_amdgcn_s_getreg((3 << 11) | 20) & 0xFu; }
#define XB_SPIN(cond, bar) do { unsigned _sp = 0; while (cond) { __builtin_amdgcn_s_sleep(1); \
    if ((++_sp & 255u) == 0u) { if (xb_ld(&(bar)[XB_TMO])) break; if (_sp > XB_SPIN_CAP) { atomicAdd(&(bar)[XB_TMO], 1u); break; } } } } while (0)

struct XcdBarrier {
    unsigned* bar; unsigned x;
    volatile LAS unsigned* st;
};

__device__ __forceinline__ XcdBarrier xcd_barrier_post(unsigned* bar, volatile LAS unsigned* st) {
    XcdBarrier b; b.bar = bar; b.x = xb_xcc_id(); b.st = st;
    if (threadIdx.x == 0) (void)xb_add(&bar[XB_XCNT(b.x)], 1u);
    return b;
}
__device__ __forceinline__ void xcd_barrier_complete(unsigned* bar, unsigned x, unsigned& nloc, unsigned& nx) {
    const unsigned G = gridDim.x * gridDim.y * gridDim.z;
    unsigned sum, cnt, mine, sp = 0u;
    for (;;) {
        sum = 0u; cnt = 0u; mine = 0u;
#pragma unroll
        for (unsigned j = 0; j < 16; ++j) { const unsigned c = xb_ld(&bar[XB_XCNT(j)]); sum += c; cnt += (c > 0u) ? 1u : 0u; mine = (j == x) ? c : mine; }
        if (sum == G) break;
        __builtin_amdgcn_s_sleep(1);
        if ((++sp & 255u) == 0u) { if (xb_ld(&bar[XB_TMO])) break; if (sp > XB_SPIN_CAP) { atomicAdd(&bar[XB_TMO], 1u); break; } }
    }
    nloc = mine > 0u ? mine : 1u; nx = cnt > 0u ? cnt : 1u;
}

__device__ __forceinline__ void xcd_barrier(const XcdBarrier& b0_) {
    XcdBarrier b; b.bar = b0_.bar; b.st = b0_.st; b.x = xb_xcc_id(); { unsigned* bb = b.bar; asm volatile("" : "+s"(bb)); b.bar = bb; }
    asm volatile("s_waitcnt vmcnt(0)" ::: "memory");
    __syncthreads();
    if (threadIdx.x == 0) {
        unsigned* bar = b.bar;
        __builtin_amdgcn_s_waitcnt(0);
        unsigned nloc = b.st[0], nx = b.st[1];
        if (nloc == 0u) { xcd_barrier_complete(bar, b.x, nloc, nx); b.st[0] = nloc; b.st[1] = nx; }
        const unsigned old = xb_add(&bar[XB_XSUB(b.x)], 1u);
        const unsigned gen = old / nloc;
        if (old + 1u == (gen + 1u) * nloc) {
            __builtin_amdgcn_fence(__ATOMIC_RELEASE, "agent");
            asm volatile("s_waitcnt vmcnt(0)" ::: "memory");
            const unsigned og = xb_add(&bar[XB_TOP], 1u);
            const unsigned tg = og / nx;
            if (og + 1u == (tg + 1u) * nx) xb_add(&bar[XB_TOPGEN], 1u);
            else XB_SPIN(xb_ld(&bar[XB_TOPGEN]) == tg, bar);
            __builtin_amdgcn_fence(__ATOMIC_ACQUIRE, "agent");
            xb_add(&bar[XB_XGEN(b.x)], 1u);
            asm volatile("s_waitcnt vmcnt(0)" ::: "memory");
        } else {
            XB_SPIN(xb_ld(&bar[XB_XGEN(b.x)]) == gen, bar);
            __builtin_amdgcn_fence(__ATOMIC_ACQUIRE, "agent");
            asm volatile("s_waitcnt vmcnt(0)" ::: "memory");
        }
    }
    __syncthreads();
}


__global__ void __launch_bounds__(512) fwd_megakernel(Args a) {
    extern __shared__ __attribute__((aligned(16))) unsigned char lds_raw[];
    LAS unsigned char* lds = (LAS unsigned char*)lds_raw;
    cg::grid_group grid = cg::this_grid();
#define GSYNC() xcd_barrier(xbar)
    const int wave = __builtin_amdgcn_readfirstlane(threadIdx.x >> 6);
    const int G = gridDim.x, bx = blockIdx.x;
    volatile LAS unsigned* xst = (volatile LAS unsigned*)(lds + LDS_BYTES - 64);
    if (threadIdx.x < 2) xst[threadIdx.x] = 0u;
    __syncthreads();
    grid.sync();
    XcdBarrier xbar = xcd_barrier_post((unsigned*)(a.ws + WS_BAR), xst);
    const int vcu = (G % 8 == 0) ? (bx % 8) * (G / 8) + bx / 8 : bx;
    const int gw = vcu * 8 + wave, NGW = G * 8;
    unsigned char* ws = a.ws;
    float* X = a.out;
    bf16_t* XB = (bf16_t*)(ws + WS_XB); float* SSQ = (float*)(ws + WS_SSQ); float* SSQZ = (float*)(ws + WS_SSQZ);
    float* ROPEC = (float*)(ws + WS_ROPE); float* ROPES = ROPEC + SEQ * 32;
    bf16_t* Z = (bf16_t*)(ws + WS_R0); bf16_t* H = (bf16_t*)(ws + WS_R0); float* MG = (float*)(ws + WS_R0); bf16_t* MB = (bf16_t*)(ws + WS_R0 + 64 * MiB);
    bf16_t* GT = (bf16_t*)(ws + WS_G); bf16_t* QC = (bf16_t*)(ws + WS_QC); bf16_t* KC = (bf16_t*)(ws + WS_KC); bf16_t* VC = (bf16_t*)(ws + WS_VC);
    bf16_t* O3 = (bf16_t*)(ws + WS_O3); float* SCR = (float*)(ws + WS_SCR) + (size_t)bx * (512 * 64);

    {
        const float* xin = a.in[I_X]; const int lane = lane_id();
        for (int m = gw; m < M_TOK; m += NGW) {
            const f32x4* xr = (const f32x4*)(xin + (size_t)m * DM) + lane; f32x4* xo = (f32x4*)(X + (size_t)m * DM) + lane; u32x2* bo = (u32x2*)(XB + (size_t)m * DM) + lane;
            float s = 0.f;
#pragma unroll
            for (int j = 0; j < 4; ++j) { const f32x4 v = xr[64 * j]; xo[64 * j] = v; s += dot4(v); u32x2 w; w.x = cvt_pk_bf16(v[0], v[1]); w.y = cvt_pk_bf16(v[2], v[3]); bo[64 * j] = w; }
            s = wave_sum(s);
            if (lane < 16) SSQ[(size_t)m * 16 + lane] = lane == 0 ? s : 0.f;
        }
        for (int i = gw * 64 + lane; i < SEQ * 32; i += NGW * 64) {
            const int pos = i >> 5, j = i & 31;
            const float inv_freq = (float)exp2(-(double)(2 * j) / 64.0 * 13.287712379549449);
            const float ang = (float)pos * inv_freq;
            const double rev = (double)ang * 0.15915494309189535; const float f = (float)(rev - floor(rev));
            ROPEC[i] = __builtin_amdgcn_cosf(f); ROPES[i] = __builtin_amdgcn_sinf(f);
        }
#ifndef NO_CONV
        convert_layer(a, 0, lds, gw, NGW, wave);
#endif
    }
    GSYNC();

    for (int l = 0; l < DEPTH; ++l) {
#ifndef NO_CONV
        if (l > 0) { convert_layer(a, l, lds, gw, NGW, wave); GSYNC(); }
#endif
        for (int half = 0; half < 2; ++half) {
#ifndef NO_FFNUP
            { pg8::Gemm g{XB, (const bf16_t*)(ws + (half ? WS_W13B : WS_W13A)), M_TOK, 2 * FF, DM, DM, 31, 0}; pg8::StaticOrder S; S.init(M_TOK, 2 * FF, G, bx);
              EpiSwiGLU E{H, SSQ}; pg8::gemm_phase(lds, g, S, E, wave); }
#endif
            GSYNC();
#ifndef NO_FFNDN
            { pg8::Gemm g{H, (const bf16_t*)(ws + (half ? WS_W2B : WS_W2A)), M_TOK, DM, FF, FF, 31, 0}; pg8::StaticOrder S; S.init(M_TOK, DM, G, bx);
              EpiResid E{X, XB, SSQ, 0.5f}; pg8::gemm_phase(lds, g, S, E, wave); }
#endif
            GSYNC();
            if (half == 1) break;
#ifndef NO_INPROJ
            { pg8::Gemm g{XB, (const bf16_t*)(ws + WS_WIG), M_TOK, 6144, DM, DM, 31, 0}; pg8::StaticOrder S; S.init(M_TOK, 6144, G, bx);
              EpiInProj E{Z, GT, KC, SSQ, SSQZ, a.in[I_BGATE] + l * 3072, ROPEC, ROPES}; pg8::gemm_phase(lds, g, S, E, wave); }
#endif
            GSYNC();
#ifndef NO_UQ
            { pg8::Gemm g{Z + Z_CQ, (const bf16_t*)(ws + WS_WUQ), M_TOK, 768, 384, ZC, 31, 0}; pg8::StaticOrder S; S.init(M_TOK, 768, G, bx);
              EpiUQ E{QC, SSQZ, ROPEC, ROPES}; pg8::gemm_phase(lds, g, S, E, wave); }
#endif
#ifndef NO_UKV
            { pg8::Gemm g{Z + Z_CKV, (const bf16_t*)(ws + WS_WUKV), M_TOK, 1024, 256, ZC, 31, 0}; pg8::StaticOrder S; S.init(M_TOK, 1024, G, G - 1 - bx);
              EpiUKV E{KC, VC, SSQZ}; pg8::gemm_phase(lds, g, S, E, wave); }
#endif
            { unsigned* NRM = (unsigned*)(ws + WS_BAR + 32768) + l * 32; const int lane = lane_id(); float mx0 = 0.f, mx1 = 0.f;
              for (int m = gw; m < M_TOK; m += NGW) { const u32x4* zp = (const u32x4*)(Z + (size_t)m * ZC + lane * 16); const u32x4 w0 = zp[0], w1 = zp[1]; float sq = 0.f;
#pragma unroll
                  for (int i = 0; i < 4; ++i) { const float a0 = bf16_lo(w0[i]), a1 = bf16_hi(w0[i]), b0 = bf16_lo(w1[i]), b1 = bf16_hi(w1[i]); sq += (a0 * a0 + a1 * a1) + (b0 * b0 + b1 * b1); }
                  sq += __shfl_xor(sq, 1); sq += __shfl_xor(sq, 2);
                  if (m < SEQ) mx0 = fmaxf(mx0, sq); else mx1 = fmaxf(mx1, sq); }
              if ((lane & 3) == 0) { __hip_atomic_fetch_max(NRM + (lane >> 2), __float_as_uint(mx0), __ATOMIC_RELAXED, __HIP_MEMORY_SCOPE_AGENT);
                                     __hip_atomic_fetch_max(NRM + 16 + (lane >> 2), __float_as_uint(mx1), __ATOMIC_RELAXED, __HIP_MEMORY_SCOPE_AGENT); } }
            GSYNC();
            {
                LAS char* al = (LAS char*)lds;
                const int nslot = (G == 256) ? 6 : (1024 + G - 1) / G;
                for (int k_ = 0; k_ < nslot; ++k_) {
                    int L;
                    if (G == 256) {
                        if (vcu < 128) L = k_ < 2 ? 2 * vcu + k_ : k_ < 4 ? 512 + 2 * vcu + (k_ - 2) : (k_ == 4 && (vcu & 1)) ? 512 + 256 + (vcu >> 1) : -1;
                        else { const int u = (vcu - 128) & 63, hi_ = vcu >= 192, hh = k_ == 0 ? (hi_ ? 2 : 3) : (hi_ ? 1 : 0);
                               L = k_ < 2 ? 256 + (((u >> 5) * 4 + hh) << 5) + (u & 31) : hi_ ? (k_ < 4 ? 512 + 384 + 2 * u + (k_ - 2) : -1) : (k_ == 2 ? 512 + 320 + u : -1); }
                    } else { L = vcu + k_ * G; if (L >= 1024) L = -1; }
                    if (L < 0) continue;
                    if (L < 256) {
#ifndef NO_C
                        const int bh = L >> 5, qb = L & 31, b = bh >> 2, h = bh & 3; const size_t r0 = (size_t)b * SEQ + qb * 256;
                        att::EpiStoreBf16<4> E{O3 + r0 * 1536 + 1024 + h * 128, 1536};
                        att::attn_body_simple<192, 128, 0, 768, 768, 512>(QC + r0 * 768 + h * 192, KC + (size_t)b * SEQ * 768 + h * 192, VC + (size_t)b * SEQ * 512 + h * 128,
                                                                     0, SEQ / 64, qb * 256, 0.07216878364870322f, 0.f, 0.f, al, E, wave);
#endif
                    } else if (L < 512) {
#ifndef NO_A
                        const int u = L - 256, bh = u >> 5, qb = u & 31, b = bh >> 2, h = bh & 3; const size_t r0 = (size_t)b * SEQ + qb * 256;
                        int li = l; asm volatile("" : "+s"(li));
                        const float lam_init = __uint_as_float(li == 0 ? 0x3e4ccccdu : li == 1 ? 0x3eb60549u : li == 2 ? 0x3ef1014cu : 0x3f0e59d5u);
                        const float* lp = a.in[I_ALAM] + l * 256; const int lane = lane_id();
                        const float s01 = wave_sum(lp[lane] * lp[64 + lane]), s23 = wave_sum(lp[128 + lane] * lp[192 + lane]);
                        const float lam = uni(expf(s01) - expf(s23) + lam_init);
                        const float slope = uni(exp2f(-2.f * (float)(h + 1)));
                        const bf16_t* zb = Z + (size_t)b * SEQ * ZC;
                        int ks0, nt0, ks1, nt1;
                        { const unsigned* NRM = (const unsigned*)(ws + WS_BAR + 32768) + l * 32 + b * 16;
#pragma unroll
                          for (int mp = 0; mp < 2; ++mp) {
                              const float q2 = __uint_as_float(__hip_atomic_load(NRM + h * 2 + mp, __ATOMIC_RELAXED, __HIP_MEMORY_SCOPE_AGENT)), k2 = __uint_as_float(__hip_atomic_load(NRM + 8 + h * 2 + mp, __ATOMIC_RELAXED, __HIP_MEMORY_SCOPE_AGENT));
                              const float dmax = uni((2.f * 0.125f * sqrtf(q2 * k2) * 1.01f + 32.f) / slope);
                              const float lo_f = (float)(qb * 256) - dmax, hi_f = (float)(qb * 256 + 256) + dmax;
                              const int lo_i = lo_f <= 0.f ? 0 : ((int)lo_f >> 7) << 7; const int hi_i = hi_f >= (float)SEQ ? SEQ : ((((int)hi_f + 127) >> 7) << 7);
                              const int hi_c = hi_i > SEQ ? SEQ : hi_i;
                              if (mp == 0) { ks0 = lo_i; nt0 = (hi_c - lo_i) >> 6; } else { ks1 = lo_i; nt1 = (hi_c - lo_i) >> 6; } } }
                        { att::EpiDiff0 E{SCR};
                          ATT_A_BODY(Z + r0 * ZC + Z_AQ + h * 128, zb + Z_AK + h * 128, zb + Z_AV + h * 128, ks0, nt0, qb * 256, 0.125f, slope, 0.f, al, E, wave); }
                        { att::EpiDiff1 E{SCR, O3 + r0 * 1536 + h * 128, 1536, a.in[I_ASUB] + l * 128, lam, 1.f - lam_init};
                          ATT_A_BODY(Z + r0 * ZC + Z_AQ + h * 128 + 64, zb + Z_AK + h * 128 + 64, zb + Z_AV + h * 128, ks1, nt1, qb * 256, 0.125f, slope, 0.f, al, E, wave); }
#endif
                    } else {
#ifndef NO_B
                        const int u = L - 512, bh = u >> 5, qb = u & 31, b = bh >> 3, hq = bh & 7; const size_t r0 = (size_t)b * SEQ + qb * 256;
                        const int ks = qb * 256 - 128 < 0 ? 0 : qb * 256 - 128, ke = qb * 256 + 384 > SEQ ? SEQ : qb * 256 + 384;
                        const float slope = uni(exp2f(-(float)(hq + 1))); const float sink = uni(a.in[I_BSINK][l * 8 + hq]);
                        const bf16_t* zb = Z + (size_t)b * SEQ * ZC;
                        att::EpiStoreBf16<2> E{O3 + r0 * 1536 + 512 + hq * 64, 1536};
                        att::attn_body<64, 64, 2, 2, ZC, ZC, ZC>(Z + r0 * ZC + Z_BQ + hq * 64, zb + Z_BK + (hq >> 2) * 64, zb + Z_BV + (hq >> 2) * 64, ks, (ke - ks) / 64, qb * 256, 0.125f, slope, sink * LOG2E, al, E, wave);
#endif
                    }
                }
                __syncthreads();
            }
            GSYNC();
#ifndef NO_BR
            { pg8::Gemm g{O3, (const bf16_t*)(ws + WS_WB), M_TOK, 3072, 512, 1536, 2, 1024}; pg8::BranchOrder S; S.init(G, bx);
              EpiGateAcc E{GT, MG, MB}; pg8::gemm_phase(lds, g, S, E, wave); }
#endif
            GSYNC();
#ifndef NO_WOUT
            { pg8::Gemm g{MB, (const bf16_t*)(ws + WS_WO), M_TOK, DM, DM, DM, 31, 0}; pg8::StaticOrder S; S.init(M_TOK, DM, G, bx);
              EpiResid E{X, XB, SSQ, 1.0f}; pg8::gemm_phase(lds, g, S, E, wave); }
#endif
            GSYNC();
        }
    }
    {
        const float* fg = a.in[I_FINN]; const int lane = lane_id();
        for (int m = gw; m < M_TOK; m += NGW) {
            const float r = rinv_sum(SSQ + (size_t)m * 16, 4, 1.f / DM);
            f32x4* xo = (f32x4*)(X + (size_t)m * DM) + lane; const f32x4* gp = (const f32x4*)fg + lane;
#pragma unroll
            for (int j = 0; j < 4; ++j) { f32x4 v = xo[64 * j]; v = v * r * gp[64 * j]; xo[64 * j] = v; }
        }
    }
}

extern "C" void kernel_launch(void* const* d_in, const int* in_sizes, int n_in, void* d_out, int out_size, void* d_ws, size_t ws_size, hipStream_t stream) {
    static int grid = 0;
    if (grid == 0) {
        if (n_in != 21 || in_sizes[0] != M_TOK * DM || out_size != M_TOK * DM || ws_size < WS_END) {
            fprintf(stderr, "kernel_launch: shape/workspace mismatch (n_in %d, in0 %d, out %d, ws %zu, need %zu)\n", n_in, n_in > 0 ? in_sizes[0] : -1, out_size, ws_size, (size_t)WS_END); grid = -1; return; }
        int dev = 0, cus = 0, per_cu = 0;
        hipGetDevice(&dev); hipDeviceGetAttribute(&cus, hipDeviceAttributeMultiprocessorCount, dev);
        if (hipFuncSetAttribute((const void*)fwd_megakernel, hipFuncAttributeMaxDynamicSharedMemorySize, LDS_BYTES) != hipSuccess) { fprintf(stderr, "kernel_launch: hipFuncSetAttribute failed\n"); grid = -1; return; }
        if (hipOccupancyMaxActiveBlocksPerMultiprocessor(&per_cu, (const void*)fwd_megakernel, 512, LDS_BYTES) != hipSuccess || per_cu < 1) { fprintf(stderr, "kernel_launch: occupancy query failed (%d)\n", per_cu); per_cu = 1; }
        (void)hipGetLastError();
        grid = cus;
    }
    if (grid < 0) return;
    if (hipMemsetAsync((char*)d_ws + WS_BAR, 0, BAR_BYTES, stream) != hipSuccess) { fprintf(stderr, "kernel_launch: memset failed\n"); return; }
    Args a{};
    for (int i = 0; i < 21; ++i) a.in[i] = (const float*)d_in[i];
    a.out = (float*)d_out; a.ws = (unsigned char*)d_ws; a.ph_lo = 0; a.ph_hi = 0;
    void* args[] = {&a};
    hipError_t e = hipLaunchCooperativeKernel((const void*)fwd_megakernel, dim3(grid), dim3(512), args, LDS_BYTES, stream);
    if (e != hipSuccess) fprintf(stderr, "cooperative launch failed: %s (grid %d)\n", hipGetErrorString(e), grid);
}
```

Measured before the change: 7.767 ms.

## Specialize ALiBi for far tiles, skip softmax max, overlap weight conversion

Several changes land together. For differential attention, key tiles lying entirely on one side of the query block get a linear ALiBi bias (slope times column) with the offset folded into the softmax constant instead of per-element abs. When a norm bound shows the logits stay safe, the running-max update is skipped. The per-layer weight conversion is split: most of it moves after the last FFN2 GEMM of the previous layer, and the W2 part after FFN1, which removes a separate grid sync. It also drops the attention-A pipeline depth from 2 to 1 and swaps __shfl_xor for a ds_bpermute helper. The risks are numerical safety of skipping the max and extra load on the FFN phases.

```diff
diff --git a/kernel.hip b/kernel.hip
--- a/kernel.hip
+++ b/kernel.hip
@@ -33,6 +33,7 @@
 __device__ __forceinline__ unsigned cvt_pk_bf16(float lo, float hi) { f32x2_t v = {lo, hi}; bf16x2_t b = __builtin_convertvector(v, bf16x2_t); return __builtin_bit_cast(unsigned, b); }
 __device__ __forceinline__ int lane_id() { int r; asm volatile("v_mbcnt_lo_u32_b32 %0, -1, 0\n\tv_mbcnt_hi_u32_b32 %0, -1, %0" : "=v"(r)); return r; }
 __device__ __forceinline__ float uni(float x) { return __int_as_float(__builtin_amdgcn_readfirstlane(__float_as_int(x))); }
+__device__ __forceinline__ float shfl_xor_f(float v, int m) { return __int_as_float(__builtin_amdgcn_ds_bpermute((lane_id() ^ m) << 2, __float_as_int(v))); }
 __device__ __forceinline__ float bf16_lo(unsigned w) { return __uint_as_float(w << 16); }
 __device__ __forceinline__ float bf16_hi(unsigned w) { return __uint_as_float(w & 0xffff0000u); }
 __device__ __forceinline__ float fast_rsq(float x) { return __builtin_amdgcn_rsqf(x); }
@@ -206,7 +207,7 @@
                         const f32x4 v = xv[m][bj][n] + acc[ai][bj][m][n] * coef;
                         *(f32x4*)(x + off) = v; s += dot4(v);
                         u32x2 w; w.x = cvt_pk_bf16(v[0], v[1]); w.y = cvt_pk_bf16(v[2], v[3]); *(u32x2*)(xb + off) = w; }
-                s += __shfl_xor(s, 16); s += __shfl_xor(s, 32);
+                s += shfl_xor_f(s, 16); s += shfl_xor_f(s, 32);
                 if (fq == 0) ssq[(size_t)row * 16 + u.pn * 4 + wc] = s; }
             asm volatile("" ::: "memory"); }
     }
@@ -223,7 +224,7 @@
                 for (int m = 0; m < 4; ++m) { const int row = row0 + ai * 128 + m * 16; const float r = rinv_sum(ssq + (size_t)row * 16, 4, 1.f / DM);
 #pragma unroll
                     for (int bj = 0; bj < 2; ++bj) { f32x4 v0 = acc[ai][bj][m][0] * r, v1 = acc[ai][bj][m][1] * r;
-                        if (u.pn >= 9) { float s = dot4(v0) + dot4(v1); s += __shfl_xor(s, 16); s += __shfl_xor(s, 32);
+                        if (u.pn >= 9) { float s = dot4(v0) + dot4(v1); s += shfl_xor_f(s, 16); s += shfl_xor_f(s, 32);
                             if (fq == 0) ssqz[(size_t)row * 24 + (u.pn - 9) * 8 + bj * 4 + wc] = s; }
                         if (u.pn == 11 && bj == 1 && wc < 2) {
                             const int pos = row & (SEQ - 1), j0 = 16 * wc + 4 * fq;
@@ -310,7 +311,7 @@
 #ifdef A_SIMPLE
 #define ATT_A_BODY att::attn_body_simple<64, 128, 1, ZC, ZC, ZC>
 #else
-#define ATT_A_BODY att::attn_body<64, 128, 1, 2, ZC, ZC, ZC>
+#define ATT_A_BODY att::attn_body<64, 128, 1, 1, ZC, ZC, ZC>
 #endif
 namespace att {
 #define SBAR() __builtin_amdgcn_sched_barrier(0)
@@ -321,16 +322,20 @@
 template <int DV> constexpr int v_rd_off(int d0, int ks, int half) { return d0 * 512 + ks * (2 * (DV / 32) * 512) + half * ((DV / 32) * 512); }
 template <int OFF> __device__ __forceinline__ s16x4 tr_read(int vb) { s16x4 r; asm volatile("ds_read_b64_tr_b16 %0, %1 offset:%2" : "=&v"(r) : "v"(vb), "i"(OFF) : "memory"); return r; }
 
-__device__ __forceinline__ void partialSM(f32x16& p0, f32x16& p1, float& m_reg, float& mn, float& alpha, float C, float thr) {
+__device__ __forceinline__ void partialSM(f32x16& p0, f32x16& p1, float& m_reg, float& mn, float& alpha, float C, float thr, float aoff = 0.f, bool nomax = false) {
+    if (nomax) { mn = m_reg; alpha = 1.f; }
+    else {
     float pmax = p0[0];
 #pragma unroll
     for (int r = 1; r < 16; ++r) pmax = fmaxf(pmax, p0[r]);
 #pragma unroll
     for (int r = 0; r < 16; ++r) pmax = fmaxf(pmax, p1[r]);
+    pmax += aoff;
     { auto rr = __builtin_amdgcn_permlane32_swap(__float_as_uint(pmax), __float_as_uint(pmax), false, false); pmax = fmaxf(__uint_as_float(rr[0]), __uint_as_float(rr[1])); }
     if (__builtin_expect(__all(pmax - m_reg <= thr), 1)) { mn = m_reg; alpha = 1.f; }
     else { mn = fmaxf(m_reg, pmax); alpha = __builtin_amdgcn_exp2f((m_reg - mn) * C); m_reg = mn; }
-    const float mnC = mn < -1e29f ? 0.f : -mn * C;
+    }
+    const float mnC = mn < -1e29f ? 0.f : (aoff - mn) * C;
 #pragma unroll
     for (int r = 0; r < 16; ++r) p0[r] = fmaf(p0[r], C, mnC);
 #pragma unroll
@@ -355,7 +360,8 @@
     PK4(p0, 0, pa0); PK4(p0, 8, pa1); PK4(p1, 0, pa2); PK4(p1, 8, pa3);
 #undef PK4
 }
-template <int DQK, int MODE, int NQR = DQK / 16> __device__ __forceinline__ void qkt(f32x16& p0, f32x16& p1, LAS const char* Ks, const bf16x8* qr, int r32, int hi, float dq, float sl, LAS const char* qlds = nullptr) {
+template <int MODE> __device__ __forceinline__ float alibi_off(int rel, float dq, float sl) { return (MODE == 1 && (rel > 63 || rel < -31)) ? (rel > 63 ? -sl : sl) * dq : 0.f; }
+template <int DQK, int MODE, int NQR = DQK / 16> __device__ __forceinline__ void qkt(f32x16& p0, f32x16& p1, LAS const char* Ks, const bf16x8* qr, int r32, int hi, float dq, float sl, LAS const char* qlds = nullptr, int rel = 0) {
     p0 = f32x16{}; p1 = f32x16{};
     if (NQR < DQK / 16) asm volatile("" : "+v"(qlds));
     const int x_ = ((r32 >> 1) & 7) << 4; int kb[4];
@@ -368,7 +374,11 @@
         const bf16x8 b1 = *(LAS const bf16x8*)(Ks + kb[d0 & 3] + (d0 >> 2) * 128 + 32 * (DQK * 2));
         p0 = __builtin_amdgcn_mfma_f32_32x32x16_bf16(b0, qf, p0, 0, 0, 0);
         p1 = __builtin_amdgcn_mfma_f32_32x32x16_bf16(b1, qf, p1, 0, 0, 0); }
-    if (MODE != 0) {
+    if (MODE == 1 && (rel > 63 || rel < -31)) {
+        const float ss = rel > 63 ? sl : -sl;
+#pragma unroll
+        for (int r = 0; r < 16; ++r) { const float c = (float)((r & 3) + 8 * (r >> 2)); p0[r] = fmaf(ss, c, p0[r]); p1[r] = fmaf(ss, c + 32.f, p1[r]); }
+    } else if (MODE != 0) {
 #pragma unroll
         for (int r = 0; r < 16; ++r) { const float c = (float)((r & 3) + 8 * (r >> 2)); const float d0 = fabsf(dq - c), d1 = fabsf(dq - 32.f - c);
             if (MODE == 1) { p0[r] = fmaf(-sl, d0, p0[r]); p1[r] = fmaf(-sl, d1, p1[r]); }
@@ -393,7 +403,7 @@
 
 template <int DQK, int DV, int MODE, int SD, int LDQ, int LDK, int LDV, int NQL = 0, class Epi>
 __device__ __forceinline__ void attn_body(const bf16_t* __restrict__ Qb, const bf16_t* __restrict__ Kh, const bf16_t* __restrict__ Vh, int kstart, int NT, int qpos0,
-                                          float scale, float slope, float sinkl2, LAS char* lds, const Epi& epi, int wave_) {
+                                          float scale, float slope, float sinkl2, LAS char* lds, const Epi& epi, int wave_, int safe_nomax = 0) {
     asm volatile("" : "+s"(Qb), "+s"(Kh), "+s"(Vh));
     constexpr int SHM_V = 64 * DV * 2, SHM_K = 64 * DQK * 2, NQ = DQK / 16, NO = DV / 32;
     constexpr int KCH = DQK / 8, NKC = 64 * KCH / 512, VCH = DV / 8, NVC = 64 * VCH / 512;
@@ -432,29 +442,30 @@
 #define RESC(a) do { if (__any((a) < 1.f)) { if (hi == 0) al_l[r32] = (a); asm volatile("s_waitcnt lgkmcnt(0)" ::: "memory"); \
     _Pragma("unroll") for (int d = 0; d < NO; ++d) _Pragma("unroll") for (int r = 0; r < 16; ++r) o[d][r] *= al_l[crow(r, hi)]; } } while (0)
     f32x16 pA0, pA1, pB0, pB1; float mnA, mnB, alA, alB; bf16x8 pa0, pa1, pa2, pa3;
+    const int rel0 = qpos0 + __builtin_amdgcn_readfirstlane(wid) * 32 - kstart;
     constexpr int SE = 0, SO = SD - 1;
     __syncthreads();
     SLOAD(SE, 0); asm volatile("s_waitcnt vmcnt(0)" ::: "memory"); SWRITE(0, SE); __syncthreads();
-    qkt<DQK, MODE, NQR>(pA0, pA1, K_lds, qr, r32, hi, dq0, sl, qlds); partialSM(pA0, pA1, m_reg, mnA, alA, C, thr);
+    qkt<DQK, MODE, NQR>(pA0, pA1, K_lds, qr, r32, hi, dq0, sl, qlds, rel0); partialSM(pA0, pA1, m_reg, mnA, alA, C, thr, alibi_off<MODE>(rel0, dq0, sl), MODE == 1 && safe_nomax && rel0 < -31);
     SLOAD(SO, 64); if constexpr (SD == 2) { if (2 < NT) SLOAD(SE, 128); }
     SWRITE(1, SO); __syncthreads();
     for (int j = 1; j + 1 < NT; j += 2) {
-        SBAR(); qkt<DQK, MODE, NQR>(pB0, pB1, K_lds + SHM_K, qr, r32, hi, dq0 - 64.f * (float)j, sl, qlds);
+        SBAR(); qkt<DQK, MODE, NQR>(pB0, pB1, K_lds + SHM_K, qr, r32, hi, dq0 - 64.f * (float)j, sl, qlds, rel0 - 64 * j);
         finishSM(pA0, pA1, alA, l_reg, pa0, pa1, pa2, pa3); SBAR();
         SLOAD(SO, (j + SD) * 64); SBAR();
-        pv_all<DV>(o, vb0, pa0, pa1, pa2, pa3); partialSM(pB0, pB1, m_reg, mnB, alB, C, thr);
+        pv_all<DV>(o, vb0, pa0, pa1, pa2, pa3); partialSM(pB0, pB1, m_reg, mnB, alB, C, thr, alibi_off<MODE>(rel0 - 64 * j, dq0 - 64.f * (float)j, sl), MODE == 1 && safe_nomax && rel0 - 64 * j < -31);
         __syncthreads(); SWRITE(0, SE);
         RESC(alB); __syncthreads();
-        SBAR(); qkt<DQK, MODE, NQR>(pA0, pA1, K_lds, qr, r32, hi, dq0 - 64.f * (float)(j + 1), sl, qlds);
+        SBAR(); qkt<DQK, MODE, NQR>(pA0, pA1, K_lds, qr, r32, hi, dq0 - 64.f * (float)(j + 1), sl, qlds, rel0 - 64 * (j + 1));
         finishSM(pB0, pB1, alB, l_reg, pa0, pa1, pa2, pa3); SBAR();
         if (SD == 1 || j + 3 < NT) SLOAD(SE, (j + 1 + SD) * 64); SBAR();
-        pv_all<DV>(o, vb0 + SHM_V, pa0, pa1, pa2, pa3); partialSM(pA0, pA1, m_reg, mnA, alA, C, thr);
+        pv_all<DV>(o, vb0 + SHM_V, pa0, pa1, pa2, pa3); partialSM(pA0, pA1, m_reg, mnA, alA, C, thr, alibi_off<MODE>(rel0 - 64 * (j + 1), dq0 - 64.f * (float)(j + 1), sl), MODE == 1 && safe_nomax && rel0 - 64 * (j + 1) < -31);
         __syncthreads(); SWRITE(1, SO);
         RESC(alA); __syncthreads();
     }
-    SBAR(); qkt<DQK, MODE, NQR>(pB0, pB1, K_lds + SHM_K, qr, r32, hi, dq0 - 64.f * (float)(NT - 1), sl, qlds);
+    SBAR(); qkt<DQK, MODE, NQR>(pB0, pB1, K_lds + SHM_K, qr, r32, hi, dq0 - 64.f * (float)(NT - 1), sl, qlds, rel0 - 64 * (NT - 1));
     finishSM(pA0, pA1, alA, l_reg, pa0, pa1, pa2, pa3); SBAR();
-    pv_all<DV>(o, vb0, pa0, pa1, pa2, pa3); partialSM(pB0, pB1, m_reg, mnB, alB, C, thr);
+    pv_all<DV>(o, vb0, pa0, pa1, pa2, pa3); partialSM(pB0, pB1, m_reg, mnB, alB, C, thr, alibi_off<MODE>(rel0 - 64 * (NT - 1), dq0 - 64.f * (float)(NT - 1), sl), MODE == 1 && safe_nomax && rel0 - 64 * (NT - 1) < -31);
     __syncthreads(); RESC(alB);
     finishSM(pB0, pB1, alB, l_reg, pa0, pa1, pa2, pa3); SBAR();
     pv_all<DV>(o, vb0 + SHM_V, pa0, pa1, pa2, pa3);
@@ -564,7 +575,7 @@
             for (int i = 0; i < 4; ++i) { const int r = 4 * q + i; float s = 0.f;
 #pragma unroll
                 for (int d0 = 0; d0 < 4; ++d0) { t[d0][i] -= lam * (o[d0][r] * rli[r]); s += t[d0][i] * t[d0][i]; }
-                s += __shfl_xor(s, 1); s += __shfl_xor(s, 2); s += __shfl_xor(s, 4); s += __shfl_xor(s, 8); s += __shfl_xor(s, 16);
+                s += shfl_xor_f(s, 1); s += shfl_xor_f(s, 2); s += shfl_xor_f(s, 4); s += shfl_xor_f(s, 8); s += shfl_xor_f(s, 16);
                 const float rn = fast_rsq(s * (1.f / 128.f) + EPS);
                 GAS bf16_t* qp = (GAS bf16_t*)Ob + (size_t)(wid * 32 + crow(r, hi)) * ldo + r32;
 #pragma unroll
@@ -576,7 +587,7 @@
 
 __device__ __forceinline__ float wave_sum(float v) {
 #pragma unroll
-    for (int o = 1; o < 64; o <<= 1) v += __shfl_xor(v, o);
+    for (int o = 1; o < 64; o <<= 1) v += shfl_xor_f(v, o);
     return v;
 }
 template <int MODE> __device__ __forceinline__ int src_col(int n) {
@@ -663,19 +674,25 @@
         *(u32x4*)(d.WT + (size_t)(n0 + n) * d.K + k0 + 8 * c) = o; }
     asm volatile("s_waitcnt lgkmcnt(0)" ::: "memory");
 }
-__device__ __forceinline__ void convert_layer(const Args& a, int l, LAS unsigned char* lds, int gw, int NGW, int wave) {
+__device__ __forceinline__ void convert_layer(const Args& a, int l, LAS unsigned char* lds, int gw, int NGW, int wave, int mask = 0) {
+    constexpr int I_W13 = (DM / 64) * (2 * FF / 32), I_W2 = (FF / 64) * (DM / 32), I_IN = (DM / 64) * (3072 / 32),
+                  I_UQ = (384 / 64) * (768 / 32), I_UKV = (256 / 64) * (1024 / 32), I_BR = (512 / 64) * (1024 / 32), I_OUT = (DM / 64) * (DM / 32);
+    constexpr int NITEMS = 2 * I_W13 + 2 * I_W2 + 2 * I_IN + I_UQ + I_UKV + 3 * I_BR + I_OUT, OFF_W2B = 2 * I_W13 + I_W2;
     int lane = lane_id(); asm volatile("" : "+v"(lane));
     LAS float* scr0 = (LAS float*)(lds + wave * 17408); LAS float* scr1 = scr0 + 64 * 33 + 32;
     unsigned char* ws = a.ws; asm volatile("" : "+s"(ws));
-    for (int it = gw; ; it += 2 * NGW) {
+    const int limit = mask == 0 ? NITEMS : mask == 1 ? NITEMS - I_W2 : I_W2;
+#define CV_MAP(i_) (mask == 0 ? (i_) : mask == 1 ? ((i_) >= OFF_W2B ? (i_) + I_W2 : (i_)) : OFF_W2B + (i_))
+    for (int it = gw; it < limit; it += 2 * NGW) {
         TrDesc d0, d1; f32x4 v0[8], v1[8];
-        if (!tr_decode(a, l, ws, it, d0)) break;
-        const bool has1 = tr_decode(a, l, ws, it + NGW, d1);
+        if (!tr_decode(a, l, ws, CV_MAP(it), d0)) break;
+        const bool has1 = (it + NGW < limit) && tr_decode(a, l, ws, CV_MAP(it + NGW), d1);
         const bool vec0 = tr_load(d0, lane, v0);
         bool vec1 = false; if (has1) vec1 = tr_load(d1, lane, v1);
         tr_finish(d0, vec0, lane, v0, scr0);
         if (has1) tr_finish(d1, vec1, lane, v1, scr1);
     }
+#undef CV_MAP
 }
 
 #define XB_TMO      128
@@ -794,9 +811,6 @@
     GSYNC();
 
     for (int l = 0; l < DEPTH; ++l) {
-#ifndef NO_CONV
-        if (l > 0) { convert_layer(a, l, lds, gw, NGW, wave); GSYNC(); }
-#endif
         for (int half = 0; half < 2; ++half) {
 #ifndef NO_FFNUP
             { pg8::Gemm g{XB, (const bf16_t*)(ws + (half ? WS_W13B : WS_W13A)), M_TOK, 2 * FF, DM, DM, 31, 0}; pg8::StaticOrder S; S.init(M_TOK, 2 * FF, G, bx);
@@ -807,6 +821,8 @@
             { pg8::Gemm g{H, (const bf16_t*)(ws + (half ? WS_W2B : WS_W2A)), M_TOK, DM, FF, FF, 31, 0}; pg8::StaticOrder S; S.init(M_TOK, DM, G, bx);
               EpiResid E{X, XB, SSQ, 0.5f}; pg8::gemm_phase(lds, g, S, E, wave); }
 #endif
+            if (half == 1) { if (l + 1 < DEPTH) convert_layer(a, l + 1, lds, gw, NGW, wave, 1); }
+            else if (l > 0) convert_layer(a, l, lds, gw, NGW, wave, 2);
             GSYNC();
             if (half == 1) break;
 #ifndef NO_INPROJ
@@ -826,7 +842,7 @@
               for (int m = gw; m < M_TOK; m += NGW) { const u32x4* zp = (const u32x4*)(Z + (size_t)m * ZC + lane * 16); const u32x4 w0 = zp[0], w1 = zp[1]; float sq = 0.f;
 #pragma unroll
                   for (int i = 0; i < 4; ++i) { const float a0 = bf16_lo(w0[i]), a1 = bf16_hi(w0[i]), b0 = bf16_lo(w1[i]), b1 = bf16_hi(w1[i]); sq += (a0 * a0 + a1 * a1) + (b0 * b0 + b1 * b1); }
-                  sq += __shfl_xor(sq, 1); sq += __shfl_xor(sq, 2);
+                  sq += shfl_xor_f(sq, 1); sq += shfl_xor_f(sq, 2);
                   if (m < SEQ) mx0 = fmaxf(mx0, sq); else mx1 = fmaxf(mx1, sq); }
               if ((lane & 3) == 0) { __hip_atomic_fetch_max(NRM + (lane >> 2), __float_as_uint(mx0), __ATOMIC_RELAXED, __HIP_MEMORY_SCOPE_AGENT);
                                      __hip_atomic_fetch_max(NRM + 16 + (lane >> 2), __float_as_uint(mx1), __ATOMIC_RELAXED, __HIP_MEMORY_SCOPE_AGENT); } }
@@ -859,7 +875,7 @@
                         const float lam = uni(expf(s01) - expf(s23) + lam_init);
                         const float slope = uni(exp2f(-2.f * (float)(h + 1)));
                         const bf16_t* zb = Z + (size_t)b * SEQ * ZC;
-                        int ks0, nt0, ks1, nt1;
+                        int ks0, nt0, ks1, nt1, sf0 = 0, sf1 = 0;
                         { const unsigned* NRM = (const unsigned*)(ws + WS_BAR + 32768) + l * 32 + b * 16;
 #pragma unroll
                           for (int mp = 0; mp < 2; ++mp) {
@@ -868,11 +884,12 @@
                               const float lo_f = (float)(qb * 256) - dmax, hi_f = (float)(qb * 256 + 256) + dmax;
                               const int lo_i = lo_f <= 0.f ? 0 : ((int)lo_f >> 7) << 7; const int hi_i = hi_f >= (float)SEQ ? SEQ : ((((int)hi_f + 127) >> 7) << 7);
                               const int hi_c = hi_i > SEQ ? SEQ : hi_i;
-                              if (mp == 0) { ks0 = lo_i; nt0 = (hi_c - lo_i) >> 6; } else { ks1 = lo_i; nt1 = (hi_c - lo_i) >> 6; } } }
+                              const int sf = (2.f * 0.125f * sqrtf(q2 * k2) * 1.01f + 8.f) < 70.f;
+                              if (mp == 0) { ks0 = lo_i; nt0 = (hi_c - lo_i) >> 6; sf0 = sf; } else { ks1 = lo_i; nt1 = (hi_c - lo_i) >> 6; sf1 = sf; } } }
                         { att::EpiDiff0 E{SCR};
-                          ATT_A_BODY(Z + r0 * ZC + Z_AQ + h * 128, zb + Z_AK + h * 128, zb + Z_AV + h * 128, ks0, nt0, qb * 256, 0.125f, slope, 0.f, al, E, wave); }
+                          ATT_A_BODY(Z + r0 * ZC + Z_AQ + h * 128, zb + Z_AK + h * 128, zb + Z_AV + h * 128, ks0, nt0, qb * 256, 0.125f, slope, 0.f, al, E, wave, sf0); }
                         { att::EpiDiff1 E{SCR, O3 + r0 * 1536 + h * 128, 1536, a.in[I_ASUB] + l * 128, lam, 1.f - lam_init};
-                          ATT_A_BODY(Z + r0 * ZC + Z_AQ + h * 128 + 64, zb + Z_AK + h * 128 + 64, zb + Z_AV + h * 128, ks1, nt1, qb * 256, 0.125f, slope, 0.f, al, E, wave); }
+                          ATT_A_BODY(Z + r0 * ZC + Z_AQ + h * 128 + 64, zb + Z_AK + h * 128 + 64, zb + Z_AV + h * 128, ks1, nt1, qb * 256, 0.125f, slope, 0.f, al, E, wave, sf1); }
 #endif
                     } else {
 #ifndef NO_B
```

After: 7.707 ms. No clear change (-0.8%).
